# Optimization experiments

Hardware: AMD Instinct MI355X
Metric: run time of the kernel (lower is better)

Reference implementation:

```python
"""One inference step of a 1-layer hybrid chunk-causal streaming encoder (Hymba-style parallel head groups).

Each layer is a single pre-RMSNorm mixer sub-layer. One combined input projection feeds two head groups:
  A) sliding-window GQA (16 q heads, 4 kv heads, head_dim 64) with QK-norm, NoPE and learned per-head
     attention sinks. The window of 128 frames is rounded to whole chunks: a frame in chunk c reads chunks c-2, c-1, c.
  B) GLA linear attention (4 heads, key dim 128, value dim 256) with a low-rank sigmoid forget gate
     (rank 16, temperature 16) and a per-token causal recurrence, evaluated in chunks of 64.
Each branch output is multiplied by its own SiLU gate path, the two are concatenated, and one output
projection is added to the residual stream.

Inputs:
  x_prompt  (BATCH, SEQ, D_MODEL)          first SEQ frames of BATCH new streams
  x_sample  (DEC_BATCH, DEC_SEQ, D_MODEL)  next frames of DEC_BATCH running streams (positions PAST_LEN..)
  cache_k, cache_v (DEPTH, DEC_BATCH, ATT_CACHE, N_KV, HEAD_DIM)  rolling window of the last
                   min(WINDOW, PAST_LEN) post-QK-norm keys / values
  state_gla (DEPTH, DEC_BATCH, N_GLA, GLA_DK, GLA_DV)  GLA recurrent state after PAST_LEN frames
  weights (leading DEPTH axis).

Returns the tuple:
  (y_prompt      (BATCH, SEQ, D_MODEL),
   y_sample      (DEC_BATCH, DEC_SEQ, D_MODEL),
   win_k_prompt  (DEPTH, BATCH, ATT_CACHE, N_KV, HEAD_DIM),
   win_v_prompt  (DEPTH, BATCH, ATT_CACHE, N_KV, HEAD_DIM),
   gla_prompt    (DEPTH, BATCH, N_GLA, GLA_DK, GLA_DV),
   win_k_sample  (DEPTH, DEC_BATCH, ATT_CACHE, N_KV, HEAD_DIM),
   win_v_sample  (DEPTH, DEC_BATCH, ATT_CACHE, N_KV, HEAD_DIM),
   gla_sample    (DEPTH, DEC_BATCH, N_GLA, GLA_DK, GLA_DV))
"""
import jax, jax.numpy as jnp
from jax import lax
import numpy as np

D_MODEL = 2048
BATCH = 8
SEQ = 4096
DEPTH = 1
DEC_BATCH = 16
DEC_SEQ = 16
PAST_LEN = 4096

CHUNK = 64
WINDOW = 128
WIN_CHUNKS = WINDOW // CHUNK
ATT_WIDTH = D_MODEL // 2
GLA_WIDTH = D_MODEL - ATT_WIDTH
HEAD_DIM = 64
N_HEADS = ATT_WIDTH // HEAD_DIM
N_KV = 4
GQA_REP = N_HEADS // N_KV
N_GLA = 4
GLA_DV = GLA_WIDTH // N_GLA
GLA_DK = GLA_DV // 2
GLA_KW = N_GLA * GLA_DK
GATE_RANK = 16
GATE_TAU = 16.0
EPS = 1e-6
ATT_SCALE = HEAD_DIM ** -0.5
ATT_CACHE = min(WINDOW, PAST_LEN)
IN_SIZES = (ATT_WIDTH, N_KV * HEAD_DIM, N_KV * HEAD_DIM, ATT_WIDTH,
            GLA_KW, GLA_KW, GLA_WIDTH, GLA_WIDTH, GATE_RANK)
IN_TOTAL = sum(IN_SIZES)
SPLITS = tuple(int(s) for s in np.cumsum(IN_SIZES)[:-1])


def rmsnorm(x, g):
    xf = x.astype(jnp.float32)
    y = xf * lax.rsqrt(jnp.mean(xf * xf, axis=-1, keepdims=True) + EPS)
    return (y * g.astype(jnp.float32)).astype(x.dtype)


def sink_softmax(s, sink):
    m = jnp.maximum(jnp.max(s, axis=-1, keepdims=True), sink)
    e = jnp.exp(s - m)
    return e / (jnp.sum(e, axis=-1, keepdims=True) + jnp.exp(sink - m))


def branch_inputs(x, norm_g, w_in, w_gate_up, b_gate, q_norm_g, k_norm_g):
    B, T, _ = x.shape
    xn = rmsnorm(x, norm_g)
    h = xn @ w_in
    qa, ka, va, ga, qg, kg, vg, gg, lr = jnp.split(h, SPLITS, axis=-1)
    qa = rmsnorm(qa.reshape(B, T, N_HEADS, HEAD_DIM), q_norm_g)
    ka = rmsnorm(ka.reshape(B, T, N_KV, HEAD_DIM), k_norm_g)
    va = va.reshape(B, T, N_KV, HEAD_DIM)
    qg = qg.reshape(B, T, N_GLA, GLA_DK) * (GLA_DK ** -0.5)
    kg = kg.reshape(B, T, N_GLA, GLA_DK)
    vg = vg.reshape(B, T, N_GLA, GLA_DV)
    log_a = jax.nn.log_sigmoid((lr @ w_gate_up + b_gate).astype(jnp.float32)) / GATE_TAU
    log_a = log_a.reshape(B, T, N_GLA, GLA_DK)
    return qa, ka, va, ga, qg, kg, vg, gg, log_a


def swa_prompt(q, k, v, sinks):
    B, S = q.shape[:2]
    n = S // CHUNK
    L = (WIN_CHUNKS + 1) * CHUNK
    qb = q.reshape(B, n, CHUNK, N_KV, GQA_REP, HEAD_DIM).astype(jnp.float32)
    pad = ((0, 0), (WINDOW, 0), (0, 0), (0, 0))
    kp = jnp.pad(k, pad).reshape(B, n + WIN_CHUNKS, CHUNK, N_KV, HEAD_DIM)
    vp = jnp.pad(v, pad).reshape(B, n + WIN_CHUNKS, CHUNK, N_KV, HEAD_DIM)
    kband = jnp.concatenate([kp[:, i:i + n] for i in range(WIN_CHUNKS + 1)], axis=2)
    vband = jnp.concatenate([vp[:, i:i + n] for i in range(WIN_CHUNKS + 1)], axis=2)
    key_pos = jnp.arange(n)[:, None] * CHUNK - WINDOW + jnp.arange(L)[None, :]
    valid = key_pos >= 0
    s = jnp.einsum('bnqgrd,bnkgd->bngrqk', qb, kband.astype(jnp.float32)) * ATT_SCALE
    s = jnp.where(valid[None, :, None, None, None, :], s, -jnp.inf)
    sink = sinks.astype(jnp.float32).reshape(N_KV, GQA_REP)[None, None, :, :, None, None]
    p = sink_softmax(s, sink)
    o = jnp.einsum('bngrqk,bnkgd->bnqgrd', p.astype(v.dtype), vband)
    return o.reshape(B, S, ATT_WIDTH)


def swa_sample(q, k_new, v_new, cache_k, cache_v, sinks):
    B, T = q.shape[:2]
    keys = jnp.concatenate([cache_k.astype(k_new.dtype), k_new], axis=1)
    vals = jnp.concatenate([cache_v.astype(v_new.dtype), v_new], axis=1)
    qg = q.reshape(B, T, N_KV, GQA_REP, HEAD_DIM).astype(jnp.float32)
    s = jnp.einsum('btgrd,bsgd->bgrts', qg, keys.astype(jnp.float32)) * ATT_SCALE
    sink = sinks.astype(jnp.float32).reshape(N_KV, GQA_REP)[None, :, :, None, None]
    p = sink_softmax(s, sink)
    o = jnp.einsum('bgrts,bsgd->btgrd', p.astype(vals.dtype), vals).reshape(B, T, ATT_WIDTH)
    return o, keys[:, -ATT_CACHE:], vals[:, -ATT_CACHE:]


def gla_scan(q, k, v, log_a, s0):
    B, T, H, _ = q.shape
    blk = min(CHUNK, T)
    n = T // blk

    def blocks(a):
        return jnp.moveaxis(a.astype(jnp.float32).reshape(B, n, blk, H, a.shape[-1]), 1, 0)

    causal = jnp.tril(jnp.ones((blk, blk), dtype=bool))

    def step(S, inp):
        qc, kc, vc, ac = inp
        bcum = jnp.cumsum(ac, axis=1)
        diff = bcum[:, :, None] - bcum[:, None, :]
        decay = jnp.exp(jnp.where(causal[None, :, :, None, None], diff, -jnp.inf))
        att = jnp.einsum('bijhd,bjhd->bhij', qc[:, :, None] * decay, kc)
        o = (jnp.einsum('bhij,bjhe->bihe', att, vc)
             + jnp.einsum('bihd,bhde->bihe', qc * jnp.exp(bcum), S))
        blast = bcum[:, -1]
        S = (jnp.exp(blast)[..., None] * S
             + jnp.einsum('bjhd,bjhe->bhde', kc * jnp.exp(blast[:, None] - bcum), vc))
        return S, o

    S, o = lax.scan(step, s0.astype(jnp.float32), (blocks(q), blocks(k), blocks(v), blocks(log_a)))
    o = jnp.moveaxis(o, 0, 1).reshape(B, T, H, v.shape[-1])
    return o, S


def merge(x, o_attn, ga, o_gla, gg, gla_norm_g, w_out):
    B, T, _ = x.shape
    o_gla = rmsnorm(o_gla.astype(x.dtype), gla_norm_g).reshape(B, T, GLA_WIDTH)
    mix = jnp.concatenate([o_attn * jax.nn.silu(ga), o_gla * jax.nn.silu(gg)], axis=-1)
    return x + mix @ w_out


def setup_inputs(seed: int = 0) -> dict:
    key = jax.random.key(seed)
    ks = jax.random.split(key, 16)
    f32 = jnp.float32
    nrm = jax.random.normal
    return {
        "x_prompt": nrm(ks[0], (BATCH, SEQ, D_MODEL), f32),
        "x_sample": nrm(ks[1], (DEC_BATCH, DEC_SEQ, D_MODEL), f32),
        "cache_k": nrm(ks[2], (DEPTH, DEC_BATCH, ATT_CACHE, N_KV, HEAD_DIM), f32),
        "cache_v": nrm(ks[3], (DEPTH, DEC_BATCH, ATT_CACHE, N_KV, HEAD_DIM), f32),
        "state_gla": nrm(ks[4], (DEPTH, DEC_BATCH, N_GLA, GLA_DK, GLA_DV), f32) * 0.5,
        "norm_g": 1.0 + 0.02 * nrm(ks[5], (DEPTH, D_MODEL), f32),
        "w_in": nrm(ks[6], (DEPTH, D_MODEL, IN_TOTAL), f32) * D_MODEL ** -0.5,
        "w_gate_up": nrm(ks[7], (DEPTH, GATE_RANK, GLA_KW), f32) * GATE_RANK ** -0.5,
        "b_gate": 0.1 * nrm(ks[8], (DEPTH, GLA_KW), f32),
        "q_norm_g": 1.0 + 0.02 * nrm(ks[9], (DEPTH, HEAD_DIM), f32),
        "k_norm_g": 1.0 + 0.02 * nrm(ks[10], (DEPTH, HEAD_DIM), f32),
        "sinks": 0.5 * nrm(ks[11], (DEPTH, N_HEADS), f32),
        "gla_norm_g": 1.0 + 0.02 * nrm(ks[12], (DEPTH, GLA_DV), f32),
        "w_out": nrm(ks[13], (DEPTH, ATT_WIDTH + GLA_WIDTH, D_MODEL), f32) * (ATT_WIDTH + GLA_WIDTH) ** -0.5,
    }


def reference(x_prompt, x_sample, cache_k, cache_v, state_gla, norm_g, w_in, w_gate_up, b_gate,
              q_norm_g, k_norm_g, sinks, gla_norm_g, w_out):
    h_p, h_s = x_prompt, x_sample
    pk, pv, ps, sk, sv, ss = [], [], [], [], [], []
    for l in range(DEPTH):
        qa, ka, va, ga, qg, kg, vg, gg, la = branch_inputs(
            h_p, norm_g[l], w_in[l], w_gate_up[l], b_gate[l], q_norm_g[l], k_norm_g[l])
        oa = swa_prompt(qa, ka, va, sinks[l])
        s0 = jnp.zeros((h_p.shape[0], N_GLA, GLA_DK, GLA_DV), jnp.float32)
        og, sg = gla_scan(qg, kg, vg, la, s0)
        h_p = merge(h_p, oa, ga, og, gg, gla_norm_g[l], w_out[l])
        pk.append(ka[:, -ATT_CACHE:])
        pv.append(va[:, -ATT_CACHE:])
        ps.append(sg.astype(state_gla.dtype))
        qa, ka, va, ga, qg, kg, vg, gg, la = branch_inputs(
            h_s, norm_g[l], w_in[l], w_gate_up[l], b_gate[l], q_norm_g[l], k_norm_g[l])
        oa, nk, nv = swa_sample(qa, ka, va, cache_k[l], cache_v[l], sinks[l])
        og, sg = gla_scan(qg, kg, vg, la, state_gla[l])
        h_s = merge(h_s, oa, ga, og, gg, gla_norm_g[l], w_out[l])
        sk.append(nk)
        sv.append(nv)
        ss.append(sg.astype(state_gla.dtype))
    return (h_p, h_s, jnp.stack(pk), jnp.stack(pv), jnp.stack(ps), jnp.stack(sk), jnp.stack(sv), jnp.stack(ss))
```

## Files before the change

### kernel.hip

```cpp
#include <hip/hip_runtime.h>
#include <hip/hip_cooperative_groups.h>
#include <cstdio>
#include <cstdint>
namespace cg = cooperative_groups;
namespace pg8 {
#define PG8_LAS __attribute__((address_space(3)))
typedef unsigned short bf16_t;
typedef short bf16x8 __attribute__((ext_vector_type(8)));
typedef float f32x4 __attribute__((ext_vector_type(4)));
typedef unsigned u32x4 __attribute__((ext_vector_type(4)));
constexpr int BM = 256, BK = 64, HALF = 128, HTB = HALF * BK * 2  , STAGE_BYTES = 8 * HTB, NXCD = 8, WGM = 8;

__host__ __device__ __forceinline__ int lds_byte(int r, int c) { const int st = (r >> 4) * 2 + (c >> 5), rr = r & 15, cc = c & 31, ob = rr * 64 + cc * 2; return st * 1024 + (ob ^ (((ob >> 9) & 1) << 5)); }
__host__ __device__ __forceinline__ void stage_rc(int b, int& R, int& C) { const int st = b / 1024, sb = b % 1024, swz = sb ^ (((sb >> 9) & 1) << 5); R = (st >> 1) * 16 + swz / 64; C = (st & 1) * 32 + (swz % 64) / 2; }
__host__ __device__ __forceinline__ int perm32(int rho) { const int n = rho >> 4, i = rho & 15; return 8 * (i >> 2) + 4 * n + (i & 3); }

struct Unit { int pm, pn; };
struct Gemm { const bf16_t* A; const bf16_t* Bt; int M, N, K; };

struct StaticOrder {
    int nM, nN, nwg, G, c;
    __host__ __device__ void init(int M, int N, int G_, int c_) { nM = M / BM; nN = N / BM; nwg = nM * nN; G = G_; c = c_; }
    __host__ __device__ bool next(int i, Unit& u) const {
        const long L = (long)i * G + c; if (L >= nwg) return false;
        int wgid = (int)L; { const int q = nwg / NXCD, r = nwg % NXCD, xcd = wgid % NXCD, off = wgid / NXCD; wgid = (xcd < r ? xcd * (q + 1) : r * (q + 1) + (xcd - r) * q) + off; }
        const int nig = WGM * nN, gid = wgid / nig, fm = gid * WGM, gsz = (nM - fm) < WGM ? (nM - fm) : WGM;
        u.pm = fm + ((wgid % nig) % gsz); u.pn = (wgid % nig) / gsz; return true;
    }
    __device__ __forceinline__ void a_ready(const Unit&) const {}
    __device__ __forceinline__ void done(const Unit&) const {}
};

__device__ __forceinline__ unsigned cvt_pk_bf16(float lo, float hi) { unsigned r; asm volatile("v_cvt_pk_bf16_f32 %0, %1, %2" : "=v"(r) : "v"(lo), "v"(hi)); return r; }
struct EpiH {
    static constexpr bool PERM = true, AFTER_DRAIN = false;
    bf16_t* O; int ldc;
    __device__ __forceinline__ void operator()(const f32x4 (&acc)[2][2][4][2], const Unit& u, int wr, int wc, int fr, int fq) const {
        const int row0 = u.pm * BM + wr * 64 + fr, col0 = u.pn * BM + wc * 32 + 8 * fq;
#pragma unroll
        for (int ai = 0; ai < 2; ++ai)
#pragma unroll
            for (int m = 0; m < 4; ++m) { bf16_t* rowp = O + (size_t)(row0 + ai * HALF + m * 16) * ldc + col0;
#pragma unroll
                for (int bj = 0; bj < 2; ++bj) { const f32x4 v0 = acc[ai][bj][m][0], v1 = acc[ai][bj][m][1];
                    u32x4 w; w.x = cvt_pk_bf16(v0[0], v0[1]); w.y = cvt_pk_bf16(v0[2], v0[3]); w.z = cvt_pk_bf16(v1[0], v1[1]); w.w = cvt_pk_bf16(v1[2], v1[3]);
                    *(u32x4*)(rowp + bj * HALF) = w; } }
    }
};
struct EpiRes {
    static constexpr bool PERM = false, AFTER_DRAIN = false;
    const float* xa; const float* xb; float* C; int split_pm;
    __device__ __forceinline__ void operator()(const f32x4 (&acc)[2][2][4][2], const Unit& u, int wr, int wc, int fr, int fq) const {
        const int lrow0 = wr * 64 + fr, col0 = u.pn * BM + wc * 32 + 4 * fq;
        const float* xt = (u.pm < split_pm) ? xa + (size_t)u.pm * BM * 2048 : xb + (size_t)(u.pm - split_pm) * BM * 2048;
        float* ct = C + (size_t)u.pm * BM * 2048;
#pragma unroll
        for (int ai = 0; ai < 2; ++ai)
#pragma unroll
            for (int m = 0; m < 4; ++m) { const size_t off = (size_t)(lrow0 + ai * HALF + m * 16) * 2048 + col0;
#pragma unroll
                for (int bj = 0; bj < 2; ++bj)
#pragma unroll
                    for (int n = 0; n < 2; ++n) *(f32x4*)(ct + off + bj * HALF + n * 16) = acc[ai][bj][m][n] + *(const f32x4*)(xt + off + bj * HALF + n * 16); }
    }
};
template <class Epi, class Sched, bool ALIGN_EPI = false, bool SP2 = false>
__device__ __forceinline__ void gemm_phase(PG8_LAS unsigned char* lds, const Gemm g, const Sched& S, const Epi& E) {
    const int tid = threadIdx.x, wid = __builtin_amdgcn_readfirstlane(tid >> 6), lane = tid & 63, wr = wid >> 2, wc = wid & 3, fr = lane & 15, fq = lane >> 4;
    const int K = g.K, nt = K / BK;
    unsigned voffA[2], voffB[2];
#pragma unroll
    for (int i = 0; i < 2; ++i) { int R, C; stage_rc(tid * 16 + i * 8192, R, C); const int Rb = Epi::PERM ? ((R & ~31) + perm32(R & 31)) : R;
        voffA[i] = (unsigned)(R * K + C) * 2u; voffB[i] = (unsigned)(Rb * K + C) * 2u; }
    const size_t kstep = (size_t)(BK * 2);
    const size_t hstep = (size_t)HALF * K * 2;
    const size_t tstep = 2 * hstep;
    const unsigned ldsw = (unsigned)wid * 1024u;
    const int aoff = lds_byte(wr * 64 + fr, fq * 8), boff = lds_byte(wc * 32 + fr, fq * 8);
#define PG8_SA(b, h) (((b) * 2 + (h)) * HTB)
#define PG8_SB(b, h) ((4 + (b) * 2 + (h)) * HTB)
#define PG8_STAGE(bufoff, gbase, voff) do { _Pragma("unroll") for (int _i = 0; _i < 2; ++_i) \
        __builtin_amdgcn_global_load_lds((const unsigned*)((const char*)(gbase) + (voff)[_i]), (PG8_LAS unsigned*)(lds + (bufoff) + ldsw + _i * 8192), 16, 0, 0); } while (0)
#define PG8_LDA(dst, b, h) do { _Pragma("unroll") for (int m = 0; m < 4; ++m) _Pragma("unroll") for (int k = 0; k < 2; ++k) dst[m][k] = *(const PG8_LAS bf16x8*)(lds + PG8_SA(b, h) + aoff + m * 2048 + k * 1024); } while (0)
#define PG8_LDB(dst, b, h) do { _Pragma("unroll") for (int n = 0; n < 2; ++n) _Pragma("unroll") for (int k = 0; k < 2; ++k) dst[n][k] = *(const PG8_LAS bf16x8*)(lds + PG8_SB(b, h) + boff + n * 2048 + k * 1024); } while (0)
#define PG8_MMA(ai, bj, At, Bt) do { __builtin_amdgcn_s_setprio(1); _Pragma("unroll") for (int m = 0; m < 4; ++m) _Pragma("unroll") for (int n = 0; n < 2; ++n) _Pragma("unroll") for (int k = 0; k < 2; ++k) \
        acc[ai][bj][m][n] = __builtin_amdgcn_mfma_f32_16x16x32_bf16(Bt[n][k], At[m][k], acc[ai][bj][m][n], 0, 0, 0); __builtin_amdgcn_s_setprio(0); } while (0)
#define PG8_WAIT_V(n) asm volatile("s_waitcnt vmcnt(" #n ")" ::: "memory")
#define PG8_WAIT_L(n) asm volatile("s_waitcnt lgkmcnt(" #n ")" ::: "memory")
#define PG8_BAR __builtin_amdgcn_s_barrier()
#define PG8_SCHED __builtin_amdgcn_sched_barrier(0)
    Unit cur, nxt; int ui = 0;
    if (!S.next(0, cur)) return;
    f32x4 acc[2][2][4][2];
#pragma unroll
    for (int a = 0; a < 2; ++a)
#pragma unroll
        for (int b = 0; b < 2; ++b)
#pragma unroll
            for (int m = 0; m < 4; ++m)
#pragma unroll
                for (int n = 0; n < 2; ++n) acc[a][b][m][n] = (f32x4){0.f, 0.f, 0.f, 0.f};
    bf16x8 At[4][2], B0[2][2], B1[2][2];
    const char* cA = (const char*)g.A + (size_t)cur.pm * tstep; const char* cB = (const char*)g.Bt + (size_t)cur.pn * tstep;
    S.a_ready(cur);
    if constexpr (SP2) {
        PG8_STAGE(PG8_SB(0, 0), cB, voffB); PG8_STAGE(PG8_SB(0, 1), cB + hstep, voffB); PG8_STAGE(PG8_SA(0, 0), cA, voffA); PG8_STAGE(PG8_SA(0, 1), cA + hstep, voffA);
        if (wr == 1) PG8_BAR;
        PG8_WAIT_V(2); PG8_BAR;
        PG8_STAGE(PG8_SB(1, 0), cB + kstep, voffB); PG8_STAGE(PG8_SA(1, 0), cA + kstep, voffA); PG8_STAGE(PG8_SB(1, 1), cB + hstep + kstep, voffB);
        PG8_WAIT_V(6); PG8_BAR;
    } else {
        PG8_STAGE(PG8_SB(0, 0), cB, voffB); PG8_STAGE(PG8_SA(0, 0), cA, voffA); PG8_STAGE(PG8_SB(0, 1), cB + hstep, voffB); PG8_STAGE(PG8_SA(0, 1), cA + hstep, voffA);
        if (wr == 1) PG8_BAR;
        PG8_WAIT_V(4); PG8_BAR;
        PG8_STAGE(PG8_SB(1, 0), cB + kstep, voffB); PG8_STAGE(PG8_SA(1, 0), cA + kstep, voffA); PG8_STAGE(PG8_SB(1, 1), cB + hstep + kstep, voffB);
        PG8_WAIT_V(6); PG8_BAR;
    }
    for (;;) {
        const bool has_next = S.next(ui + 1, nxt);
        const char* nA = has_next ? (const char*)g.A + (size_t)nxt.pm * tstep : cA; const char* nB = has_next ? (const char*)g.Bt + (size_t)nxt.pn * tstep : cB;
        for (int t = 0; t < nt; t += 2) {
            const bool last = (t == nt - 2);
            const char* a1 = cA + (size_t)(t + 1) * kstep;
            const char* a2 = last ? nA : cA + (size_t)(t + 2) * kstep; const char* b2 = last ? nB : cB + (size_t)(t + 2) * kstep;
            const char* a3 = a2 + kstep; const char* b3 = b2 + kstep;
            if (last && has_next) S.a_ready(nxt);
            if constexpr (SP2) {
            PG8_LDB(B0, 0, 0); PG8_LDB(B1, 0, 1); PG8_SCHED; PG8_LDA(At, 0, 0); PG8_STAGE(PG8_SA(1, 1), a1 + hstep, voffA);
            PG8_WAIT_V(8); PG8_WAIT_L(0); PG8_BAR; PG8_MMA(0, 0, At, B0); PG8_MMA(0, 1, At, B1); PG8_BAR; PG8_SCHED;
            PG8_LDA(At, 0, 1); PG8_STAGE(PG8_SB(0, 0), b2, voffB); PG8_STAGE(PG8_SB(0, 1), b2 + hstep, voffB); PG8_STAGE(PG8_SA(0, 0), a2, voffA);
            PG8_WAIT_V(8); PG8_WAIT_L(0); PG8_BAR; PG8_MMA(1, 0, At, B0); PG8_MMA(1, 1, At, B1); PG8_BAR; PG8_SCHED;
            PG8_LDB(B0, 1, 0); PG8_LDB(B1, 1, 1); PG8_SCHED; PG8_LDA(At, 1, 0); PG8_STAGE(PG8_SA(0, 1), a2 + hstep, voffA);
            PG8_WAIT_V(8); PG8_WAIT_L(0); PG8_BAR; PG8_MMA(0, 0, At, B0); PG8_MMA(0, 1, At, B1); PG8_BAR; PG8_SCHED;
            PG8_LDA(At, 1, 1); PG8_STAGE(PG8_SB(1, 0), b3, voffB); PG8_STAGE(PG8_SB(1, 1), b3 + hstep, voffB); PG8_STAGE(PG8_SA(1, 0), a3, voffA);
            PG8_WAIT_V(8); PG8_WAIT_L(0); PG8_BAR; PG8_MMA(1, 0, At, B0); PG8_MMA(1, 1, At, B1); PG8_BAR; PG8_SCHED;
            } else {
            PG8_LDB(B0, 0, 0); PG8_SCHED; PG8_LDA(At, 0, 0); PG8_STAGE(PG8_SA(1, 1), a1 + hstep, voffA);
            PG8_WAIT_L(8); PG8_BAR; PG8_WAIT_L(0); PG8_MMA(0, 0, At, B0); PG8_BAR; PG8_SCHED;
            PG8_LDB(B1, 0, 1); PG8_STAGE(PG8_SB(0, 0), b2, voffB);
            PG8_BAR; PG8_WAIT_L(0); PG8_MMA(0, 1, At, B1); PG8_BAR;
            PG8_LDA(At, 0, 1); PG8_STAGE(PG8_SA(0, 0), a2, voffA);
            PG8_BAR; PG8_WAIT_L(0); PG8_MMA(1, 0, At, B0); PG8_BAR; PG8_SCHED;
            PG8_STAGE(PG8_SB(0, 1), b2 + hstep, voffB);
            PG8_WAIT_V(6); PG8_BAR; PG8_MMA(1, 1, At, B1); PG8_BAR;
            PG8_LDB(B0, 1, 0); PG8_SCHED; PG8_LDA(At, 1, 0); PG8_STAGE(PG8_SA(0, 1), a2 + hstep, voffA);
            PG8_WAIT_L(8); PG8_BAR; PG8_WAIT_L(0); PG8_MMA(0, 0, At, B0); PG8_BAR; PG8_SCHED;
            PG8_LDB(B1, 1, 1); PG8_STAGE(PG8_SB(1, 0), b3, voffB);
            PG8_BAR; PG8_WAIT_L(0); PG8_MMA(0, 1, At, B1); PG8_BAR;
            PG8_LDA(At, 1, 1); PG8_STAGE(PG8_SA(1, 0), a3, voffA);
            PG8_BAR; PG8_WAIT_L(0); PG8_MMA(1, 0, At, B0); PG8_BAR; PG8_SCHED;
            PG8_STAGE(PG8_SB(1, 1), b3 + hstep, voffB);
            PG8_WAIT_V(6); PG8_BAR; PG8_MMA(1, 1, At, B1); PG8_BAR;
            }
        }
        if constexpr (ALIGN_EPI) { if (wr == 0) PG8_BAR; }
        if constexpr (!Epi::AFTER_DRAIN) { E(acc, cur, wr, wc, fr, fq); S.done(cur); }
        if (!has_next) break;
#pragma unroll
        for (int a = 0; a < 2; ++a)
#pragma unroll
            for (int b = 0; b < 2; ++b)
#pragma unroll
                for (int m = 0; m < 4; ++m)
#pragma unroll
                    for (int n = 0; n < 2; ++n) acc[a][b][m][n] = (f32x4){0.f, 0.f, 0.f, 0.f};
        cur = nxt; cA = nA; cB = nB; ++ui;
        if constexpr (ALIGN_EPI) { if (wr == 1) PG8_BAR; }
    }
    PG8_WAIT_V(0);
    if constexpr (!ALIGN_EPI) { if (wr == 0) PG8_BAR; }
    PG8_BAR;
    if constexpr (Epi::AFTER_DRAIN) { E.fused(acc, cur, wr, wc, fr, fq, lds, wid, lane); S.done(cur); }
#undef PG8_SA
#undef PG8_SB
#undef PG8_STAGE
#undef PG8_LDA
#undef PG8_LDB
#undef PG8_MMA
#undef PG8_WAIT_V
#undef PG8_WAIT_L
#undef PG8_BAR
#undef PG8_SCHED
}
}
#define LAS __attribute__((address_space(3)))
#define DI __device__ __forceinline__
typedef unsigned short bf16;
typedef short bf16x8 __attribute__((ext_vector_type(8)));
typedef float f32x4 __attribute__((ext_vector_type(4)));
typedef float f32x16 __attribute__((ext_vector_type(16)));
typedef unsigned u32x4 __attribute__((ext_vector_type(4)));
typedef unsigned u32x2 __attribute__((ext_vector_type(2)));
typedef float f32x2_t __attribute__((ext_vector_type(2)));
typedef __bf16 bf16x2_t __attribute__((ext_vector_type(2)));

constexpr int DM = 2048, NB = 8, SEQL = 4096, DECB = 16, DECS = 16;
constexpr int MP = NB * SEQL, MS = DECB * DECS, MT = MP + MS;
constexpr int NIN = 5648, LDH = 5888;
constexpr int C_QA = 0, C_KA = 1024, C_VA = 1280, C_GA = 1536, C_QG = 2560, C_KG = 3072, C_VG = 3584, C_GG = 4608, C_LR = 5632;
constexpr float EPS = 1e-6f;
constexpr size_t MiB = 1u << 20;
constexpr size_t WS_WG = 0, WS_WO = 24 * MiB, WS_XB = 32 * MiB, WS_MIX = 161 * MiB, WS_H = 290 * MiB, WS_L = 662 * MiB, WS_D = 694 * MiB, WS_END = 695 * MiB;
static_assert(WS_H + (size_t)MT * LDH * 2 <= WS_L && (size_t)LDH * DM * 2 <= WS_WO && WS_XB + (size_t)MT * DM * 2 <= WS_MIX && WS_MIX + (size_t)MT * DM * 2 <= WS_H, "ws map");
constexpr size_t O_YP = 0, O_YS = (size_t)MP * DM, O_WKP = O_YS + (size_t)MS * DM, O_WVP = O_WKP + 262144, O_GP = O_WVP + 262144,
                 O_WKS = O_GP + 1048576, O_WVS = O_WKS + 524288, O_GS = O_WVS + 524288, O_END = O_GS + 2097152;
constexpr int LDS_BYTES = 147456;
constexpr int NTHREADS = 512;

struct Params {
    const float *x_p, *x_s, *cache_k, *cache_v, *state, *norm_g, *w_in, *w_gu, *b_gate, *qng, *kng, *sinks, *gng, *w_out;
    float* out; unsigned char* ws;
};

DI unsigned pk2(float lo, float hi) { f32x2_t v = {lo, hi}; bf16x2_t b = __builtin_convertvector(v, bf16x2_t); return __builtin_bit_cast(unsigned, b); }
DI float bflo(unsigned u) { return __uint_as_float(u << 16); }
DI float bfhi(unsigned u) { return __uint_as_float(u & 0xffff0000u); }
DI float wave_sum(float v) {
#pragma unroll
    for (int o = 1; o < 64; o <<= 1) v += __shfl_xor(v, o);
    return v;
}
DI float silu(float x) { return x / (1.f + __expf(-x)); }
#define MFMA32(a, b, c) __builtin_amdgcn_mfma_f32_32x32x16_bf16((a), (b), (c), 0, 0, 0)
DI f32x16 zero16() { f32x16 z;
#pragma unroll
    for (int i = 0; i < 16; ++i) z[i] = 0.f;
    return z; }
template <int S> DI bf16x8 pack_step(const f32x16& x) {
    u32x4 p; p.x = pk2(x[8 * S + 0], x[8 * S + 1]); p.y = pk2(x[8 * S + 2], x[8 * S + 3]); p.z = pk2(x[8 * S + 4], x[8 * S + 5]); p.w = pk2(x[8 * S + 6], x[8 * S + 7]);
    return __builtin_bit_cast(bf16x8, p);
}
DI bf16x8 lds_b128(LAS const unsigned char* p) { return *(LAS const bf16x8*)p; }
DI bf16x8 lds_2xb64(LAS const unsigned char* p0, LAS const unsigned char* p1) {
    const u32x2 a = *(LAS const u32x2*)p0, b = *(LAS const u32x2*)p1; u32x4 r; r.x = a.x; r.y = a.y; r.z = b.x; r.w = b.y; return __builtin_bit_cast(bf16x8, r);
}

DI void p0_transpose_item(const float* W, const float* rs, int K, int N, bf16* WT, LAS float* scr, int item, int lane) {
    const int nblk = (N + 31) / 32, kb = item / nblk, nb = item % nblk, k0 = 64 * kb, n0 = 32 * nb;
#pragma unroll 8
    for (int i = 0; i < 32; ++i) { const int kk = 2 * i + (lane >> 5), n = n0 + (lane & 31);
        float v = (n < N) ? W[(size_t)(k0 + kk) * N + n] : 0.f; if (rs) v *= rs[k0 + kk];
        scr[kk * 33 + (lane & 31)] = v; }
    asm volatile("s_waitcnt lgkmcnt(0)" ::: "memory");
    const int c = lane & 7;
#pragma unroll
    for (int j = 0; j < 4; ++j) { const int n = (lane >> 3) + 8 * j; LAS const float* s = scr + (8 * c) * 33 + n;
        u32x4 o; o.x = pk2(s[0 * 33], s[1 * 33]); o.y = pk2(s[2 * 33], s[3 * 33]); o.z = pk2(s[4 * 33], s[5 * 33]); o.w = pk2(s[6 * 33], s[7 * 33]);
        *(u32x4*)(WT + (size_t)(n0 + n) * K + k0 + 8 * c) = o; }
    asm volatile("s_waitcnt lgkmcnt(0)" ::: "memory");
}
DI void p0_prologue(const Params& P, LAS unsigned char* lds, int tid) {
    const int lane = tid & 63, wave = tid >> 6, G = gridDim.x;
    const int gw = blockIdx.x * 8 + wave, NGW = G * 8;
    LAS float* scr = (LAS float*)(lds + wave * 16384);
    bf16* WG = (bf16*)(P.ws + WS_WG); bf16* WO = (bf16*)(P.ws + WS_WO); bf16* XB = (bf16*)(P.ws + WS_XB);
    constexpr int I_IN = (DM / 64) * ((NIN + 31) / 32), I_OUT = (DM / 64) * (DM / 32);
    for (int it = gw; it < I_IN + I_OUT; it += NGW) {
        if (it < I_IN) p0_transpose_item(P.w_in, P.norm_g, DM, NIN, WG, scr, it, lane);
        else p0_transpose_item(P.w_out, nullptr, DM, DM, WO, scr, it - I_IN, lane);
    }
    { const size_t n16 = (size_t)(LDH - 5664) * DM * 2 / 16; u32x4* z = (u32x4*)(WG + (size_t)5664 * DM);
      for (size_t i = (size_t)blockIdx.x * NTHREADS + tid; i < n16; i += (size_t)G * NTHREADS) z[i] = (u32x4){0u, 0u, 0u, 0u}; }
    for (int r = gw; r < MT; r += NGW) {
        const float* src = (r < MP) ? P.x_p + (size_t)r * DM : P.x_s + (size_t)(r - MP) * DM;
        const f32x4* xr = (const f32x4*)src + lane;
        f32x4 v[8]; float s = 0.f;
#pragma unroll
        for (int j = 0; j < 8; ++j) { v[j] = xr[64 * j]; s += (v[j].x * v[j].x + v[j].y * v[j].y) + (v[j].z * v[j].z + v[j].w * v[j].w); }
        const float rstd = rsqrtf(wave_sum(s) * (1.f / DM) + EPS);
        u32x2* o8 = (u32x2*)(XB + (size_t)r * DM) + lane;
#pragma unroll
        for (int j = 0; j < 8; ++j) { u32x2 w; w.x = pk2(v[j].x * rstd, v[j].y * rstd); w.y = pk2(v[j].z * rstd, v[j].w * rstd); o8[64 * j] = w; }
    }
}
DI void load8_h(const bf16* p, float (&v)[8]) { const u32x4 r = *(const u32x4*)p; v[0] = bflo(r.x); v[1] = bfhi(r.x); v[2] = bflo(r.y); v[3] = bfhi(r.y); v[4] = bflo(r.z); v[5] = bfhi(r.z); v[6] = bflo(r.w); v[7] = bfhi(r.w); }
DI void load8_f(const float* p, float (&v)[8]) { const f32x4 a = *(const f32x4*)p, b = *(const f32x4*)(p + 4); v[0] = a.x; v[1] = a.y; v[2] = a.z; v[3] = a.w; v[4] = b.x; v[5] = b.y; v[6] = b.z; v[7] = b.w; }
DI void store8_f(float* p, const float (&v)[8]) { *(f32x4*)p = (f32x4){v[0], v[1], v[2], v[3]}; *(f32x4*)(p + 4) = (f32x4){v[4], v[5], v[6], v[7]}; }
DI void norm8(float (&v)[8], const float* g, int part, float extra) {
    float ss = 0.f;
#pragma unroll
    for (int i = 0; i < 8; ++i) ss += v[i] * v[i];
    ss += __shfl_xor(ss, 1); ss += __shfl_xor(ss, 2); ss += __shfl_xor(ss, 4);
    const float rs = rsqrtf(ss * (1.f / 64.f) + EPS) * extra;
    const f32x4 g0 = *(const f32x4*)(g + part * 8), g1 = *(const f32x4*)(g + part * 8 + 4);
    v[0] *= rs * g0.x; v[1] *= rs * g0.y; v[2] *= rs * g0.z; v[3] *= rs * g0.w; v[4] *= rs * g1.x; v[5] *= rs * g1.y; v[6] *= rs * g1.z; v[7] *= rs * g1.w;
}
DI void win_items(const Params& P, int tid) {
    const bf16* H = (const bf16*)(P.ws + WS_H);
    const int ngrp = 4096 + 8192;
    for (int gt = blockIdx.x * NTHREADS + tid; gt < ((ngrp * 8 + 63) & ~63); gt += gridDim.x * NTHREADS) {
        int grp = gt >> 3; const int part = gt & 7; const bool act = grp < ngrp; if (!act) grp = 0;
        float kv[8], vv[8]; float* ok; float* ov; bool do_norm = true;
        if (grp < 4096) { const int b = grp >> 9, j = (grp >> 2) & 127, g = grp & 3; const size_t hrow = (size_t)b * SEQL + (SEQL - 128) + j;
            load8_h(H + hrow * LDH + C_KA + g * 64 + part * 8, kv); load8_h(H + hrow * LDH + C_VA + g * 64 + part * 8, vv);
            const size_t o = ((size_t)(b * 128 + j) * 4 + g) * 64 + part * 8; ok = P.out + O_WKP + o; ov = P.out + O_WVP + o; }
        else { const int s = grp - 4096, b = s >> 9, j = (s >> 2) & 127, g = s & 3;
            const size_t o = ((size_t)(b * 128 + j) * 4 + g) * 64 + part * 8; ok = P.out + O_WKS + o; ov = P.out + O_WVS + o;
            if (j < 112) { const size_t ci = ((size_t)(b * 128 + j + 16) * 4 + g) * 64 + part * 8; load8_f(P.cache_k + ci, kv); load8_f(P.cache_v + ci, vv); do_norm = false; }
            else { const size_t hrow = (size_t)MP + b * DECS + (j - 112);
                load8_h(H + hrow * LDH + C_KA + g * 64 + part * 8, kv); load8_h(H + hrow * LDH + C_VA + g * 64 + part * 8, vv); } }
        float kn[8];
#pragma unroll
        for (int i = 0; i < 8; ++i) kn[i] = kv[i];
        norm8(kn, P.kng, part, 1.f);
        if (do_norm) {
#pragma unroll
            for (int i = 0; i < 8; ++i) kv[i] = kn[i]; }
        if (act) { store8_f(ok, kv); store8_f(ov, vv); }
    }
}

constexpr int AK_STRIDE = 144, AV_STRIDE = 400, AO_STRIDE = 144;
constexpr int A_K_OFF = 0, A_V_OFF = 192 * AK_STRIDE  , A_O_OFF = A_V_OFF + 64 * AV_STRIDE  , A_END = A_O_OFF + 8 * 32 * AO_STRIDE  ;
static_assert(A_END <= LDS_BYTES, "attention LDS");
DI void att_unit(const Params& P, LAS unsigned char* lds, int tid, int u) {
    asm volatile("" : "+v"(tid));
    const bf16* H = (const bf16*)(P.ws + WS_H); bf16* MIX = (bf16*)(P.ws + WS_MIX);
    const int lane = tid & 63, w = tid >> 6, r32 = lane & 31, hh = lane >> 5;
    const bool sample = u >= 2048;
    int b, c, g; if (!sample) { b = u >> 8; c = (u >> 2) & 63; g = u & 3; } else { const int v = u - 2048; b = v >> 2; c = 0; g = v & 3; }
    const int j_lo = sample ? 0 : ((c >= 2) ? 0 : (2 - c) * 64), j_hi = sample ? 144 : 192;
    const size_t krow0 = sample ? (size_t)MP + b * DECS - 128 : (size_t)b * SEQL + (size_t)(c - 2) * 64;
#pragma unroll
    for (int i = 0; i < 3; ++i) { const int p = tid + NTHREADS * i, key = p >> 3, part = p & 7;
        const bool valid = key >= j_lo && key < j_hi, cached = sample && key < 128;
        float kv[8];
#pragma unroll
        for (int e = 0; e < 8; ++e) kv[e] = 0.f;
        if (valid) { if (cached) load8_f(P.cache_k + ((size_t)(b * 128 + key) * 4 + g) * 64 + part * 8, kv); else load8_h(H + (krow0 + key) * LDH + C_KA + g * 64 + part * 8, kv); }
        float kn[8];
#pragma unroll
        for (int e = 0; e < 8; ++e) kn[e] = kv[e];
        norm8(kn, P.kng, part, 1.f);
        if (!cached) {
#pragma unroll
            for (int e = 0; e < 8; ++e) kv[e] = kn[e]; }
        u32x4 o; o.x = pk2(kv[0], kv[1]); o.y = pk2(kv[2], kv[3]); o.z = pk2(kv[4], kv[5]); o.w = pk2(kv[6], kv[7]);
        *(LAS u32x4*)(lds + A_K_OFF + key * AK_STRIDE + part * 16) = o; }
#pragma unroll
    for (int it = 0; it < 2; ++it) { const int q = tid + NTHREADS * it;
        if (q < 768) { const int kp = q % 96, part = q / 96; float v0[8], v1[8];
#pragma unroll
            for (int e = 0; e < 8; ++e) { v0[e] = 0.f; v1[e] = 0.f; }
            const int k0 = 2 * kp, k1 = 2 * kp + 1;
            if (k0 >= j_lo && k0 < j_hi) { if (sample && k0 < 128) load8_f(P.cache_v + ((size_t)(b * 128 + k0) * 4 + g) * 64 + part * 8, v0); else load8_h(H + (krow0 + k0) * LDH + C_VA + g * 64 + part * 8, v0); }
            if (k1 >= j_lo && k1 < j_hi) { if (sample && k1 < 128) load8_f(P.cache_v + ((size_t)(b * 128 + k1) * 4 + g) * 64 + part * 8, v1); else load8_h(H + (krow0 + k1) * LDH + C_VA + g * 64 + part * 8, v1); }
#pragma unroll
            for (int e = 0; e < 8; ++e) *(LAS unsigned*)(lds + A_V_OFF + (8 * part + e) * AV_STRIDE + kp * 4) = pk2(v0[e], v1[e]); } }
    const int r = w >> 1, th = w & 1, tl = 32 * th + r32, hq = g * 4 + r;
    const bool qvalid = sample ? (tl < DECS) : true;
    const size_t qrow = sample ? (size_t)MP + b * DECS + (qvalid ? tl : 0) : (size_t)b * SEQL + (size_t)c * 64 + tl;
    bf16x8 qf[4];
    { float qv[4][8]; float ss = 0.f;
#pragma unroll
      for (int s = 0; s < 4; ++s) { load8_h(H + qrow * LDH + C_QA + hq * 64 + 16 * s + 8 * hh, qv[s]);
#pragma unroll
          for (int e = 0; e < 8; ++e) ss += qv[s][e] * qv[s][e]; }
      ss += __shfl_xor(ss, 32);
      const float rs = rsqrtf(ss * (1.f / 64.f) + EPS) * 0.125f;
#pragma unroll
      for (int s = 0; s < 4; ++s) { const f32x4 g0 = *(const f32x4*)(P.qng + 16 * s + 8 * hh), g1 = *(const f32x4*)(P.qng + 16 * s + 8 * hh + 4);
          u32x4 o; o.x = pk2(qv[s][0] * rs * g0.x, qv[s][1] * rs * g0.y); o.y = pk2(qv[s][2] * rs * g0.z, qv[s][3] * rs * g0.w);
          o.z = pk2(qv[s][4] * rs * g1.x, qv[s][5] * rs * g1.y); o.w = pk2(qv[s][6] * rs * g1.z, qv[s][7] * rs * g1.w); qf[s] = __builtin_bit_cast(bf16x8, o); } }
    const float sink = P.sinks[hq];
    __syncthreads();
    f32x16 oacc[2]; oacc[0] = zero16(); oacc[1] = zero16();
    float m = sink, l = 0.f;
#pragma unroll
    for (int t = 0; t < 6; ++t) {
        if (32 * t + 32 > j_lo && 32 * t < j_hi) {
            f32x16 a = zero16();
#pragma unroll
            for (int s = 0; s < 4; ++s) a = MFMA32(lds_b128(lds + A_K_OFF + (32 * t + r32) * AK_STRIDE + (16 * s + 8 * hh) * 2), qf[s], a);
            float tm = -INFINITY;
#pragma unroll
            for (int e = 0; e < 16; ++e) { const int key = 32 * t + 8 * (e >> 2) + 4 * hh + (e & 3); const bool ok = key >= j_lo && key < j_hi;
                a[e] = ok ? a[e] : -INFINITY; tm = fmaxf(tm, a[e]); }
            tm = fmaxf(tm, __shfl_xor(tm, 32));
            const float mn = fmaxf(m, tm), sc = __expf(m - mn); m = mn;
            float ls = 0.f;
#pragma unroll
            for (int e = 0; e < 16; ++e) { const float p = __expf(a[e] - m); a[e] = p; ls += p; }
            l = l * sc + ls;
#pragma unroll
            for (int e = 0; e < 16; ++e) { oacc[0][e] *= sc; oacc[1][e] *= sc; }
            const bf16x8 p0 = pack_step<0>(a), p1 = pack_step<1>(a);
#pragma unroll
            for (int dt = 0; dt < 2; ++dt) {
                LAS const unsigned char* vb = lds + A_V_OFF + (32 * dt + r32) * AV_STRIDE + (32 * t + 4 * hh) * 2;
                oacc[dt] = MFMA32(lds_2xb64(vb, vb + 16), p0, oacc[dt]);
                oacc[dt] = MFMA32(lds_2xb64(vb + 32, vb + 48), p1, oacc[dt]);
            }
        }
    }
    l += __shfl_xor(l, 32);
    l += __expf(sink - m);
    const float inv_l = 1.f / l;
    LAS unsigned char* ost = lds + A_O_OFF + w * 32 * AO_STRIDE;
#pragma unroll
    for (int dt = 0; dt < 2; ++dt)
#pragma unroll
        for (int q4 = 0; q4 < 4; ++q4) { u32x2 o; o.x = pk2(oacc[dt][4 * q4] * inv_l, oacc[dt][4 * q4 + 1] * inv_l); o.y = pk2(oacc[dt][4 * q4 + 2] * inv_l, oacc[dt][4 * q4 + 3] * inv_l);
            *(LAS u32x2*)(ost + r32 * AO_STRIDE + (32 * dt + 8 * q4 + 4 * hh) * 2) = o; }
    __syncthreads();
#pragma unroll
    for (int it = 0; it < 4; ++it) { const int row = (lane >> 3) + 8 * it, part = lane & 7, t2 = 32 * th + row;
        const bool ok = sample ? (t2 < DECS) : true;
        if (ok) { const size_t hrow = sample ? (size_t)MP + b * DECS + t2 : (size_t)b * SEQL + (size_t)c * 64 + t2;
            const u32x4 ov = *(LAS const u32x4*)(ost + row * AO_STRIDE + part * 16);
            float gv[8]; load8_h(H + hrow * LDH + C_GA + hq * 64 + part * 8, gv);
            u32x4 o; o.x = pk2(bflo(ov.x) * silu(gv[0]), bfhi(ov.x) * silu(gv[1])); o.y = pk2(bflo(ov.y) * silu(gv[2]), bfhi(ov.y) * silu(gv[3]));
            o.z = pk2(bflo(ov.z) * silu(gv[4]), bfhi(ov.z) * silu(gv[5])); o.w = pk2(bflo(ov.w) * silu(gv[6]), bfhi(ov.w) * silu(gv[7]));
            *(u32x4*)(MIX + hrow * DM + hq * 64 + part * 8) = o; } }
}
constexpr int GQ_STRIDE = 272, GT_STRIDE = 144, GO_STRIDE = 528;
constexpr int G_QD = 0, G_KD = G_QD + 64 * GQ_STRIDE  , G_KT = G_KD + 64 * GQ_STRIDE  , G_VT = G_KT + 128 * GT_STRIDE  ,
              G_ATT = G_VT + 256 * GT_STRIDE  , G_OST = G_ATT + 64 * GT_STRIDE  , G_SEG = G_OST + 64 * GO_STRIDE  , G_DV = G_SEG + 8 * 128 * 4  , G_END = G_DV + 512;
static_assert(G_END <= LDS_BYTES, "GLA LDS");
template <bool FULL>
DI void gla_run(const Params& P, LAS unsigned char* lds, int tid, int kind, int item) {
    asm volatile("" : "+v"(tid));
    const bf16* H = (const bf16*)(P.ws + WS_H); bf16* MIX = (bf16*)(P.ws + WS_MIX);
    float* LBUF = (float*)(P.ws + WS_L); float* DBUF = (float*)(P.ws + WS_D);
    const int lane = tid & 63, w = tid >> 6, r32 = lane & 31, hh = lane >> 5;
    const bool sample = kind == 2;
    const int grp = sample ? 0 : (item & 7), bh = sample ? item : (item >> 3);
    const int b = bh >> 2, hd = bh & 3;
    const int c_begin = sample ? 0 : 8 * grp, nchunks = sample ? 1 : 8, T = sample ? DECS : 64;
    const size_t row0 = sample ? (size_t)MP + b * DECS : (size_t)b * SEQL;
    const int dp = lane, d0 = 2 * dp;
    float wg0[16], wg1[16];
#pragma unroll
    for (int r = 0; r < 16; ++r) { const f32x2_t t2 = *(const f32x2_t*)(P.w_gu + (size_t)r * 512 + hd * 128 + d0); wg0[r] = t2.x; wg1[r] = t2.y; }
    const f32x2_t bg = *(const f32x2_t*)(P.b_gate + hd * 128 + d0);
    f32x16 S[4];
#pragma unroll
    for (int mt = 0; mt < 4; ++mt) S[mt] = zero16();
    if (sample) { const float* sp = P.state + ((size_t)bh * 128) * 256 + 32 * w + r32;
#pragma unroll
        for (int mt = 0; mt < 4; ++mt)
#pragma unroll
            for (int e = 0; e < 16; ++e) S[mt][e] = sp[(size_t)(32 * mt + 8 * (e >> 2) + 4 * hh + (e & 3)) * 256]; }
    else if (FULL) {
        for (int gp = 0; gp < grp; ++gp) { const float* lp = LBUF + ((size_t)(bh * 8 + gp) * 128) * 256 + 32 * w + r32; const float* dpv = DBUF + (size_t)(bh * 8 + gp) * 128;
#pragma unroll
            for (int mt = 0; mt < 4; ++mt)
#pragma unroll
                for (int q4 = 0; q4 < 4; ++q4) { const f32x4 d4 = *(const f32x4*)(dpv + 32 * mt + 8 * q4 + 4 * hh);
#pragma unroll
                    for (int e = 0; e < 4; ++e) S[mt][4 * q4 + e] = S[mt][4 * q4 + e] * d4[e] + lp[(size_t)(32 * mt + 8 * q4 + 4 * hh + e) * 256]; } } }
    float gt0 = 0.f, gt1 = 0.f;
    LAS float* seg = (LAS float*)(lds + G_SEG); LAS float* dvec = (LAS float*)(lds + G_DV);
    for (int c = c_begin; c < c_begin + nchunks; ++c) {
        const size_t rowb = row0 + (size_t)c * 64;
        float cs0[8], cs1[8]; unsigned qraw[8], kraw[8];
        float run0 = 0.f, run1 = 0.f;
#pragma unroll
        for (int i = 0; i < 8; ++i) { const int t = 8 * w + i; const bool tv = t < T;
            float la0 = 0.f, la1 = 0.f; qraw[i] = 0u; kraw[i] = 0u;
            if (tv) { const bf16* hr = H + (rowb + t) * LDH;
                float lr[16]; { float a[8], bb[8]; load8_h(hr + C_LR, a); load8_h(hr + C_LR + 8, bb);
#pragma unroll
                    for (int e = 0; e < 8; ++e) { lr[e] = a[e]; lr[8 + e] = bb[e]; } }
                float z0 = bg.x, z1 = bg.y;
#pragma unroll
                for (int r = 0; r < 16; ++r) { z0 += lr[r] * wg0[r]; z1 += lr[r] * wg1[r]; }
                la0 = (fminf(z0, 0.f) - __logf(1.f + __expf(-fabsf(z0)))) * (1.f / 16.f);
                la1 = (fminf(z1, 0.f) - __logf(1.f + __expf(-fabsf(z1)))) * (1.f / 16.f);
                if (FULL) qraw[i] = *(const unsigned*)(hr + C_QG + hd * 128 + d0); kraw[i] = *(const unsigned*)(hr + C_KG + hd * 128 + d0); }
            run0 += la0; run1 += la1; cs0[i] = run0; cs1[i] = run1; }
        seg[w * 128 + d0] = run0; seg[w * 128 + d0 + 1] = run1;
        u32x4 vraw[2][2];
#pragma unroll
        for (int it = 0; it < 2; ++it) { const int unit = tid + NTHREADS * it, tp = unit & 31, dvb = unit >> 5;
#pragma unroll
            for (int k = 0; k < 2; ++k) { const int t = 2 * tp + k; vraw[it][k] = (u32x4){0u, 0u, 0u, 0u};
                if (t < T) vraw[it][k] = *(const u32x4*)(H + (rowb + t) * LDH + C_VG + hd * 256 + 8 * dvb); } }
        __syncthreads();
        float pre0 = 0.f, pre1 = 0.f, tot0 = 0.f, tot1 = 0.f;
#pragma unroll
        for (int ww = 0; ww < 8; ++ww) { const f32x2_t sv = *(LAS const f32x2_t*)(seg + ww * 128 + d0); tot0 += sv.x; tot1 += sv.y; if (ww < w) { pre0 += sv.x; pre1 += sv.y; } }
        if (w == 0) { dvec[d0] = __expf(tot0); dvec[d0 + 1] = __expf(tot1); }
        gt0 += tot0; gt1 += tot1;
        unsigned ko0[4], ko1[4];
#pragma unroll
        for (int i = 0; i < 8; ++i) { const int t = 8 * w + i;
            const float bc0 = pre0 + cs0[i], bc1 = pre1 + cs1[i];
            const float q0 = bflo(qraw[i]), q1 = bfhi(qraw[i]), k0 = bflo(kraw[i]), k1 = bfhi(kraw[i]);
            const float e0 = __expf(bc0), e1 = __expf(bc1);
            if (FULL) { *(LAS unsigned*)(lds + G_QD + t * GQ_STRIDE + dp * 4) = pk2(q0 * e0 * 0.08838834764831845f, q1 * e1 * 0.08838834764831845f);
                *(LAS unsigned*)(lds + G_KD + t * GQ_STRIDE + dp * 4) = pk2(k0 * __expf(-bc0), k1 * __expf(-bc1)); }
            const float o0 = k0 * __expf(tot0 - bc0), o1 = k1 * __expf(tot1 - bc1);
            if (i & 1) { ko0[i >> 1] = pk2(__uint_as_float(ko0[i >> 1]), o0); ko1[i >> 1] = pk2(__uint_as_float(ko1[i >> 1]), o1); }
            else { ko0[i >> 1] = __float_as_uint(o0); ko1[i >> 1] = __float_as_uint(o1); } }
        *(LAS u32x4*)(lds + G_KT + d0 * GT_STRIDE + w * 16) = (u32x4){ko0[0], ko0[1], ko0[2], ko0[3]};
        *(LAS u32x4*)(lds + G_KT + (d0 + 1) * GT_STRIDE + w * 16) = (u32x4){ko1[0], ko1[1], ko1[2], ko1[3]};
#pragma unroll
        for (int it = 0; it < 2; ++it) { const int unit = tid + NTHREADS * it, tp = unit & 31, dvb = unit >> 5;
            const u32x4 a = vraw[it][0], bq = vraw[it][1];
            LAS unsigned char* vb = lds + G_VT + (8 * dvb) * GT_STRIDE + tp * 4;
            *(LAS unsigned*)(vb + 0 * GT_STRIDE) = (a.x & 0xffffu) | (bq.x << 16); *(LAS unsigned*)(vb + 1 * GT_STRIDE) = (a.x >> 16) | (bq.x & 0xffff0000u);
            *(LAS unsigned*)(vb + 2 * GT_STRIDE) = (a.y & 0xffffu) | (bq.y << 16); *(LAS unsigned*)(vb + 3 * GT_STRIDE) = (a.y >> 16) | (bq.y & 0xffff0000u);
            *(LAS unsigned*)(vb + 4 * GT_STRIDE) = (a.z & 0xffffu) | (bq.z << 16); *(LAS unsigned*)(vb + 5 * GT_STRIDE) = (a.z >> 16) | (bq.z & 0xffff0000u);
            *(LAS unsigned*)(vb + 6 * GT_STRIDE) = (a.w & 0xffffu) | (bq.w << 16); *(LAS unsigned*)(vb + 7 * GT_STRIDE) = (a.w >> 16) | (bq.w & 0xffff0000u); }
        __syncthreads();
        if (FULL) {
        if (w < 3) { const int it = (w >= 1), jt = (w == 2);
            f32x16 a = zero16();
#pragma unroll
            for (int s = 0; s < 8; ++s) a = MFMA32(lds_b128(lds + G_KD + (32 * jt + r32) * GQ_STRIDE + (16 * s + 8 * hh) * 2), lds_b128(lds + G_QD + (32 * it + r32) * GQ_STRIDE + (16 * s + 8 * hh) * 2), a);
            const int i = 32 * it + r32;
#pragma unroll
            for (int q4 = 0; q4 < 4; ++q4) { float v[4];
#pragma unroll
                for (int e = 0; e < 4; ++e) { const int j = 32 * jt + 8 * q4 + 4 * hh + e; v[e] = (j <= i) ? a[4 * q4 + e] : 0.f; }
                *(LAS u32x2*)(lds + G_ATT + i * GT_STRIDE + (32 * jt + 8 * q4 + 4 * hh) * 2) = (u32x2){pk2(v[0], v[1]), pk2(v[2], v[3])}; } }
        else if (w == 3) {
#pragma unroll
            for (int q4 = 0; q4 < 4; ++q4) *(LAS u32x2*)(lds + G_ATT + r32 * GT_STRIDE + (32 + 8 * q4 + 4 * hh) * 2) = (u32x2){0u, 0u}; }
        __syncthreads();
        f32x16 oacc[2]; oacc[0] = zero16(); oacc[1] = zero16();
#pragma unroll
        for (int mt = 0; mt < 4; ++mt) {
            const bf16x8 s0 = pack_step<0>(S[mt]), s1 = pack_step<1>(S[mt]);
#pragma unroll
            for (int it = 0; it < 2; ++it) { LAS const unsigned char* qb = lds + G_QD + (32 * it + r32) * GQ_STRIDE + (32 * mt + 4 * hh) * 2;
                oacc[it] = MFMA32(s0, lds_2xb64(qb, qb + 16), oacc[it]);
                oacc[it] = MFMA32(s1, lds_2xb64(qb + 32, qb + 48), oacc[it]); } }
#pragma unroll
        for (int s = 0; s < 4; ++s) { const bf16x8 va = lds_b128(lds + G_VT + (32 * w + r32) * GT_STRIDE + (16 * s + 8 * hh) * 2);
#pragma unroll
            for (int it = 0; it < 2; ++it) oacc[it] = MFMA32(va, lds_b128(lds + G_ATT + (32 * it + r32) * GT_STRIDE + (16 * s + 8 * hh) * 2), oacc[it]); }
#pragma unroll
        for (int it = 0; it < 2; ++it)
#pragma unroll
            for (int q4 = 0; q4 < 4; ++q4)
                *(LAS u32x2*)(lds + G_OST + (32 * it + r32) * GO_STRIDE + (32 * w + 8 * q4 + 4 * hh) * 2) = (u32x2){pk2(oacc[it][4 * q4], oacc[it][4 * q4 + 1]), pk2(oacc[it][4 * q4 + 2], oacc[it][4 * q4 + 3])};
        }
#pragma unroll
        for (int mt = 0; mt < 4; ++mt) {
#pragma unroll
            for (int q4 = 0; q4 < 4; ++q4) { const f32x4 dv4 = *(LAS const f32x4*)(dvec + 32 * mt + 8 * q4 + 4 * hh);
                S[mt][4 * q4] *= dv4.x; S[mt][4 * q4 + 1] *= dv4.y; S[mt][4 * q4 + 2] *= dv4.z; S[mt][4 * q4 + 3] *= dv4.w; }
#pragma unroll
            for (int s = 0; s < 4; ++s) S[mt] = MFMA32(lds_b128(lds + G_KT + (32 * mt + r32) * GT_STRIDE + (16 * s + 8 * hh) * 2), lds_b128(lds + G_VT + (32 * w + r32) * GT_STRIDE + (16 * s + 8 * hh) * 2), S[mt]); }
        __syncthreads();
        if (FULL) {
        { const int i = tid >> 3, part = tid & 7; float ov[4][8]; float ss = 0.f;
#pragma unroll
          for (int q = 0; q < 4; ++q) { const u32x4 rv = *(LAS const u32x4*)(lds + G_OST + i * GO_STRIDE + (8 * q + part) * 16);
              ov[q][0] = bflo(rv.x); ov[q][1] = bfhi(rv.x); ov[q][2] = bflo(rv.y); ov[q][3] = bfhi(rv.y); ov[q][4] = bflo(rv.z); ov[q][5] = bfhi(rv.z); ov[q][6] = bflo(rv.w); ov[q][7] = bfhi(rv.w);
#pragma unroll
              for (int e = 0; e < 8; ++e) ss += ov[q][e] * ov[q][e]; }
          ss += __shfl_xor(ss, 1); ss += __shfl_xor(ss, 2); ss += __shfl_xor(ss, 4);
          const float rs = rsqrtf(ss * (1.f / 256.f) + EPS);
          if (i < T) { const size_t hrow = rowb + i;
#pragma unroll
              for (int q = 0; q < 4; ++q) { const int cq = 8 * q + part; float gv[8]; load8_h(H + hrow * LDH + C_GG + hd * 256 + cq * 8, gv);
                  const f32x4 n0 = *(const f32x4*)(P.gng + cq * 8), n1 = *(const f32x4*)(P.gng + cq * 8 + 4);
                  u32x4 o; o.x = pk2(ov[q][0] * rs * n0.x * silu(gv[0]), ov[q][1] * rs * n0.y * silu(gv[1])); o.y = pk2(ov[q][2] * rs * n0.z * silu(gv[2]), ov[q][3] * rs * n0.w * silu(gv[3]));
                  o.z = pk2(ov[q][4] * rs * n1.x * silu(gv[4]), ov[q][5] * rs * n1.y * silu(gv[5])); o.w = pk2(ov[q][6] * rs * n1.z * silu(gv[6]), ov[q][7] * rs * n1.w * silu(gv[7]));
                  *(u32x4*)(MIX + hrow * DM + 1024 + hd * 256 + cq * 8) = o; } } }
            }
    }
    if (!FULL || sample || grp == 7) {
        float* so = (!FULL ? LBUF + ((size_t)item * 128) * 256 : P.out + (sample ? O_GS : O_GP) + ((size_t)bh * 128) * 256) + 32 * w + r32;
#pragma unroll
        for (int mt = 0; mt < 4; ++mt)
#pragma unroll
            for (int e = 0; e < 16; ++e) so[(size_t)(32 * mt + 8 * (e >> 2) + 4 * hh + (e & 3)) * 256] = S[mt][e];
        if (!FULL && w == 0) { DBUF[(size_t)item * 128 + d0] = __expf(gt0); DBUF[(size_t)item * 128 + d0 + 1] = __expf(gt1); }
    }
    __syncthreads();
}
__global__ void __launch_bounds__(NTHREADS, 2) hymba_fwd(Params P) {
    extern __shared__ __attribute__((aligned(16))) unsigned char smem[];
    LAS unsigned char* lds = (LAS unsigned char*)smem;
    cg::grid_group grid = cg::this_grid();
    const int tid = threadIdx.x, G = gridDim.x, blk = blockIdx.x;
    bf16* WG = (bf16*)(P.ws + WS_WG); bf16* WO = (bf16*)(P.ws + WS_WO); bf16* XB = (bf16*)(P.ws + WS_XB); bf16* MIX = (bf16*)(P.ws + WS_MIX); bf16* H = (bf16*)(P.ws + WS_H);

    p0_prologue(P, lds, tid);
    grid.sync();

    { pg8::Gemm g{XB, WG, MT, LDH, DM}; pg8::StaticOrder S; S.init(MT, LDH, G, blk);
      pg8::EpiH E{H, LDH};
      pg8::gemm_phase<pg8::EpiH, pg8::StaticOrder, true, true>(lds, g, S, E); }
    grid.sync();

#pragma unroll 1
    for (int ph = 0; ph < 2; ++ph) {
        if (ph == 0) win_items(P, tid);
#pragma unroll 1
        for (int v = blk; v < 256; v += G) { const int grp = v >> 5, bh = v & 31;
            const int nfull = (ph == 0) ? ((grp == 7) ? 2 : 0) : 1;
#pragma unroll 1
            for (int k = 0; k < nfull; ++k) gla_run<true>(P, lds, tid, ph == 0 ? 2 : 1, ph == 0 ? 2 * bh + k : bh * 8 + grp);
            if (ph == 0 && grp < 7) gla_run<false>(P, lds, tid, 0, bh * 8 + grp); }
        int ub, us, ue;
        if (ph == 0) { const int A0 = (G >= 64) ? 32 : G, ib = blk - (G - A0); ub = (ib >= 0) ? ib : 96; us = A0; ue = 96; } else { ub = 96 + blk; us = G; ue = 2048 + 64; }
#pragma unroll 1
        for (int u = ub; u < ue; u += us) { att_unit(P, lds, tid, u); __syncthreads(); }
        grid.sync();
    }

    { pg8::Gemm g{MIX, WO, MT, DM, DM}; pg8::StaticOrder S; S.init(MT, DM, G, blk);
      pg8::EpiRes E{P.x_p, P.x_s, P.out, MP / 256};
      pg8::gemm_phase<pg8::EpiRes, pg8::StaticOrder, true, true>(lds, g, S, E); }
}

extern "C" void kernel_launch(void* const* d_in, const int* in_sizes, int n_in, void* d_out, int out_size, void* d_ws, size_t ws_size, hipStream_t stream) {
    static int grid_blocks = 0;
    if (grid_blocks == 0) {
        if (n_in != 14 || (size_t)out_size != O_END || ws_size < WS_END) { fprintf(stderr, "kernel_launch: unexpected shapes: n_in %d out %d ws %zu (need %zu)\n", n_in, out_size, ws_size, (size_t)WS_END); grid_blocks = -1; return; }
        int dev = 0, cus = 0, per_cu = 0;
        hipGetDevice(&dev);
        hipDeviceGetAttribute(&cus, hipDeviceAttributeMultiprocessorCount, dev);
        if (hipFuncSetAttribute((const void*)hymba_fwd, hipFuncAttributeMaxDynamicSharedMemorySize, LDS_BYTES) != hipSuccess) { fprintf(stderr, "kernel_launch: hipFuncSetAttribute failed\n"); grid_blocks = -1; return; }
        if (hipOccupancyMaxActiveBlocksPerMultiprocessor(&per_cu, (const void*)hymba_fwd, NTHREADS, LDS_BYTES) != hipSuccess || per_cu < 1) { fprintf(stderr, "kernel_launch: occupancy query says %d blocks per CU\n", per_cu); per_cu = 1; }
        (void)hipGetLastError();
        grid_blocks = cus;
        fprintf(stderr, "kernel_launch: %d CUs, %d blocks/CU by the occupancy query, grid %d\n", cus, per_cu, grid_blocks);
    }
    if (grid_blocks < 0) return;
    Params p{};
    p.x_p = (const float*)d_in[0]; p.x_s = (const float*)d_in[1]; p.cache_k = (const float*)d_in[2]; p.cache_v = (const float*)d_in[3]; p.state = (const float*)d_in[4];
    p.norm_g = (const float*)d_in[5]; p.w_in = (const float*)d_in[6]; p.w_gu = (const float*)d_in[7]; p.b_gate = (const float*)d_in[8]; p.qng = (const float*)d_in[9];
    p.kng = (const float*)d_in[10]; p.sinks = (const float*)d_in[11]; p.gng = (const float*)d_in[12]; p.w_out = (const float*)d_in[13];
    p.out = (float*)d_out; p.ws = (unsigned char*)d_ws;
    void* args[] = {&p};
    hipError_t e = hipLaunchCooperativeKernel((const void*)hymba_fwd, dim3(grid_blocks), dim3(NTHREADS), args, LDS_BYTES, stream);
    if (e != hipSuccess) fprintf(stderr, "kernel_launch: cooperative launch failed: %s (grid %d)\n", hipGetErrorString(e), grid_blocks);
}
```

Baseline: 1.553 ms.

## Split GLA into prep and scan phases and software-pipeline attention loads

Restructures the middle of the persistent kernel. GLA now has a prep pass that stores transposed keys and decay vectors in new workspace buffers, then one grid sync, then a scan pass that replaces the old two-phase local/full recomputation. The attention prompt units move to a new att_loop that issues the next unit's K/V/Q global loads while the current unit computes, and uses lighter LDS-only barriers. This is meant to remove redundant GLA work and one grid-wide sync, and to hide global-memory latency, at the cost of more LDS, more registers and extra workspace traffic.

```diff
diff --git a/kernel.hip b/kernel.hip
--- a/kernel.hip
+++ b/kernel.hip
@@ -66,7 +66,8 @@
 };
 template <class Epi, class Sched, bool ALIGN_EPI = false, bool SP2 = false>
 __device__ __forceinline__ void gemm_phase(PG8_LAS unsigned char* lds, const Gemm g, const Sched& S, const Epi& E) {
-    const int tid = threadIdx.x, wid = __builtin_amdgcn_readfirstlane(tid >> 6), lane = tid & 63, wr = wid >> 2, wc = wid & 3, fr = lane & 15, fq = lane >> 4;
+    int tid_ = threadIdx.x; asm volatile("" : "+v"(tid_));
+    const int tid = tid_, wid = __builtin_amdgcn_readfirstlane(tid >> 6), lane = tid & 63, wr = wid >> 2, wc = wid & 3, fr = lane & 15, fq = lane >> 4;
     const int K = g.K, nt = K / BK;
     unsigned voffA[2], voffB[2];
 #pragma unroll
@@ -200,11 +201,11 @@
 constexpr int C_QA = 0, C_KA = 1024, C_VA = 1280, C_GA = 1536, C_QG = 2560, C_KG = 3072, C_VG = 3584, C_GG = 4608, C_LR = 5632;
 constexpr float EPS = 1e-6f;
 constexpr size_t MiB = 1u << 20;
-constexpr size_t WS_WG = 0, WS_WO = 24 * MiB, WS_XB = 32 * MiB, WS_MIX = 161 * MiB, WS_H = 290 * MiB, WS_L = 662 * MiB, WS_D = 694 * MiB, WS_END = 695 * MiB;
+constexpr size_t WS_WG = 0, WS_WO = 24 * MiB, WS_XB = 32 * MiB, WS_MIX = 161 * MiB, WS_H = 290 * MiB, WS_L = 662 * MiB, WS_D = 694 * MiB, WS_KT = 695 * MiB, WS_DV = 728 * MiB, WS_END = 730 * MiB;
 static_assert(WS_H + (size_t)MT * LDH * 2 <= WS_L && (size_t)LDH * DM * 2 <= WS_WO && WS_XB + (size_t)MT * DM * 2 <= WS_MIX && WS_MIX + (size_t)MT * DM * 2 <= WS_H, "ws map");
 constexpr size_t O_YP = 0, O_YS = (size_t)MP * DM, O_WKP = O_YS + (size_t)MS * DM, O_WVP = O_WKP + 262144, O_GP = O_WVP + 262144,
                  O_WKS = O_GP + 1048576, O_WVS = O_WKS + 524288, O_GS = O_WVS + 524288, O_END = O_GS + 2097152;
-constexpr int LDS_BYTES = 147456;
+constexpr int LDS_BYTES = 155648;
 constexpr int NTHREADS = 512;
 
 struct Params {
@@ -221,6 +222,7 @@
     return v;
 }
 DI float silu(float x) { return x / (1.f + __expf(-x)); }
+#define BAR_LDS() do { asm volatile("s_waitcnt lgkmcnt(0)" ::: "memory"); __builtin_amdgcn_s_barrier(); asm volatile("" ::: "memory"); } while (0)
 #define MFMA32(a, b, c) __builtin_amdgcn_mfma_f32_32x32x16_bf16((a), (b), (c), 0, 0, 0)
 DI f32x16 zero16() { f32x16 z;
 #pragma unroll
@@ -413,98 +415,283 @@
             o.z = pk2(bflo(ov.z) * silu(gv[4]), bfhi(ov.z) * silu(gv[5])); o.w = pk2(bflo(ov.w) * silu(gv[6]), bfhi(ov.w) * silu(gv[7]));
             *(u32x4*)(MIX + hrow * DM + hq * 64 + part * 8) = o; } }
 }
+DI void att_loop(const Params& P, LAS unsigned char* lds, int tid, int begin, int step, int end) {
+    asm volatile("" : "+v"(tid));
+    const bf16* H = (const bf16*)(P.ws + WS_H); bf16* MIX = (bf16*)(P.ws + WS_MIX);
+    const int lane = tid & 63, w = tid >> 6, r32 = lane & 31, hh = lane >> 5;
+    const int r = w >> 1, th = w & 1, tl = 32 * th + r32;
+    u32x4 kraw[3], vraw[2][2], qraw[4];
+#define ATT_ISSUE(U) do { const int b_ = (U) >> 8, c_ = ((U) >> 2) & 63, g_ = (U) & 3; const int jlo_ = (c_ >= 2) ? 0 : (2 - c_) * 64; \
+        const size_t krow0_ = (size_t)b_ * SEQL + (size_t)(c_ - 2) * 64; \
+        _Pragma("unroll") for (int i_ = 0; i_ < 3; ++i_) { const int p_ = tid + NTHREADS * i_, key_ = p_ >> 3, part_ = p_ & 7; kraw[i_] = (u32x4){0u, 0u, 0u, 0u}; \
+            if (key_ >= jlo_) kraw[i_] = *(const u32x4*)(H + (krow0_ + key_) * LDH + C_KA + g_ * 64 + part_ * 8); } \
+        _Pragma("unroll") for (int it_ = 0; it_ < 2; ++it_) { const int q_ = tid + NTHREADS * it_, kp_ = q_ % 96, part_ = q_ / 96; \
+            vraw[it_][0] = (u32x4){0u, 0u, 0u, 0u}; vraw[it_][1] = (u32x4){0u, 0u, 0u, 0u}; \
+            if (q_ < 768 && 2 * kp_ >= jlo_) { vraw[it_][0] = *(const u32x4*)(H + (krow0_ + 2 * kp_) * LDH + C_VA + g_ * 64 + part_ * 8); \
+                vraw[it_][1] = *(const u32x4*)(H + (krow0_ + 2 * kp_ + 1) * LDH + C_VA + g_ * 64 + part_ * 8); } } \
+        { const size_t qrow_ = (size_t)b_ * SEQL + (size_t)c_ * 64 + tl; \
+          _Pragma("unroll") for (int s_ = 0; s_ < 4; ++s_) qraw[s_] = *(const u32x4*)(H + qrow_ * LDH + C_QA + (g_ * 4 + r) * 64 + 16 * s_ + 8 * hh); } } while (0)
+    if (begin < end) ATT_ISSUE(begin);
+    for (int u = begin; u < end; u += step) {
+        const int b = u >> 8, c = (u >> 2) & 63, g = u & 3, hq = g * 4 + r;
+        const int j_lo = (c >= 2) ? 0 : (2 - c) * 64; constexpr int j_hi = 192;
+#pragma unroll
+        for (int i = 0; i < 3; ++i) { const int p = tid + NTHREADS * i, key = p >> 3, part = p & 7;
+            float kv[8]; { const u32x4 rw = kraw[i]; kv[0] = bflo(rw.x); kv[1] = bfhi(rw.x); kv[2] = bflo(rw.y); kv[3] = bfhi(rw.y); kv[4] = bflo(rw.z); kv[5] = bfhi(rw.z); kv[6] = bflo(rw.w); kv[7] = bfhi(rw.w); }
+            norm8(kv, P.kng, part, 1.f);
+            u32x4 o; o.x = pk2(kv[0], kv[1]); o.y = pk2(kv[2], kv[3]); o.z = pk2(kv[4], kv[5]); o.w = pk2(kv[6], kv[7]);
+            *(LAS u32x4*)(lds + A_K_OFF + key * AK_STRIDE + part * 16) = o; }
+#pragma unroll
+        for (int it = 0; it < 2; ++it) { const int q = tid + NTHREADS * it;
+            if (q < 768) { const int kp = q % 96, part = q / 96; const u32x4 a = vraw[it][0], bq = vraw[it][1];
+                LAS unsigned char* vb = lds + A_V_OFF + (8 * part) * AV_STRIDE + kp * 4;
+                *(LAS unsigned*)(vb + 0 * AV_STRIDE) = (a.x & 0xffffu) | (bq.x << 16); *(LAS unsigned*)(vb + 1 * AV_STRIDE) = (a.x >> 16) | (bq.x & 0xffff0000u);
+                *(LAS unsigned*)(vb + 2 * AV_STRIDE) = (a.y & 0xffffu) | (bq.y << 16); *(LAS unsigned*)(vb + 3 * AV_STRIDE) = (a.y >> 16) | (bq.y & 0xffff0000u);
+                *(LAS unsigned*)(vb + 4 * AV_STRIDE) = (a.z & 0xffffu) | (bq.z << 16); *(LAS unsigned*)(vb + 5 * AV_STRIDE) = (a.z >> 16) | (bq.z & 0xffff0000u);
+                *(LAS unsigned*)(vb + 6 * AV_STRIDE) = (a.w & 0xffffu) | (bq.w << 16); *(LAS unsigned*)(vb + 7 * AV_STRIDE) = (a.w >> 16) | (bq.w & 0xffff0000u); } }
+        bf16x8 qf[4];
+        { float qv[4][8]; float ss = 0.f;
+#pragma unroll
+          for (int s = 0; s < 4; ++s) { const u32x4 rw = qraw[s]; qv[s][0] = bflo(rw.x); qv[s][1] = bfhi(rw.x); qv[s][2] = bflo(rw.y); qv[s][3] = bfhi(rw.y); qv[s][4] = bflo(rw.z); qv[s][5] = bfhi(rw.z); qv[s][6] = bflo(rw.w); qv[s][7] = bfhi(rw.w);
+#pragma unroll
+              for (int e = 0; e < 8; ++e) ss += qv[s][e] * qv[s][e]; }
+          ss += __shfl_xor(ss, 32);
+          const float rs = rsqrtf(ss * (1.f / 64.f) + EPS) * 0.125f;
+#pragma unroll
+          for (int s = 0; s < 4; ++s) { const f32x4 g0 = *(const f32x4*)(P.qng + 16 * s + 8 * hh), g1 = *(const f32x4*)(P.qng + 16 * s + 8 * hh + 4);
+              u32x4 o; o.x = pk2(qv[s][0] * rs * g0.x, qv[s][1] * rs * g0.y); o.y = pk2(qv[s][2] * rs * g0.z, qv[s][3] * rs * g0.w);
+              o.z = pk2(qv[s][4] * rs * g1.x, qv[s][5] * rs * g1.y); o.w = pk2(qv[s][6] * rs * g1.z, qv[s][7] * rs * g1.w); qf[s] = __builtin_bit_cast(bf16x8, o); } }
+        const float sink = P.sinks[hq];
+        u32x4 garaw[4];
+#pragma unroll
+        for (int it = 0; it < 4; ++it) { const int row = (lane >> 3) + 8 * it, part = lane & 7; const size_t hrow = (size_t)b * SEQL + (size_t)c * 64 + 32 * th + row;
+            garaw[it] = *(const u32x4*)(H + hrow * LDH + C_GA + hq * 64 + part * 8); }
+        if (u + step < end) ATT_ISSUE(u + step);
+        BAR_LDS();
+        f32x16 oacc[2]; oacc[0] = zero16(); oacc[1] = zero16();
+        float m = sink, l = 0.f;
+#pragma unroll
+        for (int t = 0; t < 6; ++t) {
+            if (32 * t + 32 > j_lo) {
+                f32x16 a = zero16();
+#pragma unroll
+                for (int s = 0; s < 4; ++s) a = MFMA32(lds_b128(lds + A_K_OFF + (32 * t + r32) * AK_STRIDE + (16 * s + 8 * hh) * 2), qf[s], a);
+                float tm = -INFINITY;
+#pragma unroll
+                for (int e = 0; e < 16; ++e) { const int key = 32 * t + 8 * (e >> 2) + 4 * hh + (e & 3); const bool ok = key >= j_lo && key < j_hi;
+                    a[e] = ok ? a[e] : -INFINITY; tm = fmaxf(tm, a[e]); }
+                tm = fmaxf(tm, __shfl_xor(tm, 32));
+                const float mn = fmaxf(m, tm), sc = __expf(m - mn); m = mn;
+                float ls = 0.f;
+#pragma unroll
+                for (int e = 0; e < 16; ++e) { const float p = __expf(a[e] - m); a[e] = p; ls += p; }
+                l = l * sc + ls;
+#pragma unroll
+                for (int e = 0; e < 16; ++e) { oacc[0][e] *= sc; oacc[1][e] *= sc; }
+                const bf16x8 p0 = pack_step<0>(a), p1 = pack_step<1>(a);
+#pragma unroll
+                for (int dt = 0; dt < 2; ++dt) {
+                    LAS const unsigned char* vb = lds + A_V_OFF + (32 * dt + r32) * AV_STRIDE + (32 * t + 4 * hh) * 2;
+                    oacc[dt] = MFMA32(lds_2xb64(vb, vb + 16), p0, oacc[dt]);
+                    oacc[dt] = MFMA32(lds_2xb64(vb + 32, vb + 48), p1, oacc[dt]);
+                }
+            }
+        }
+        l += __shfl_xor(l, 32);
+        l += __expf(sink - m);
+        const float inv_l = 1.f / l;
+        LAS unsigned char* ost = lds + A_O_OFF + w * 32 * AO_STRIDE;
+#pragma unroll
+        for (int dt = 0; dt < 2; ++dt)
+#pragma unroll
+            for (int q4 = 0; q4 < 4; ++q4) { u32x2 o; o.x = pk2(oacc[dt][4 * q4] * inv_l, oacc[dt][4 * q4 + 1] * inv_l); o.y = pk2(oacc[dt][4 * q4 + 2] * inv_l, oacc[dt][4 * q4 + 3] * inv_l);
+                *(LAS u32x2*)(ost + r32 * AO_STRIDE + (32 * dt + 8 * q4 + 4 * hh) * 2) = o; }
+        BAR_LDS();
+#pragma unroll
+        for (int it = 0; it < 4; ++it) { const int row = (lane >> 3) + 8 * it, part = lane & 7; const size_t hrow = (size_t)b * SEQL + (size_t)c * 64 + 32 * th + row;
+            const u32x4 ov = *(LAS const u32x4*)(ost + row * AO_STRIDE + part * 16); const u32x4 gr = garaw[it];
+            u32x4 o; o.x = pk2(bflo(ov.x) * silu(bflo(gr.x)), bfhi(ov.x) * silu(bfhi(gr.x))); o.y = pk2(bflo(ov.y) * silu(bflo(gr.y)), bfhi(ov.y) * silu(bfhi(gr.y)));
+            o.z = pk2(bflo(ov.z) * silu(bflo(gr.z)), bfhi(ov.z) * silu(bfhi(gr.z))); o.w = pk2(bflo(ov.w) * silu(bflo(gr.w)), bfhi(ov.w) * silu(bfhi(gr.w)));
+            *(u32x4*)(MIX + hrow * DM + hq * 64 + part * 8) = o; }
+    }
+#undef ATT_ISSUE
+    __syncthreads();
+}
 constexpr int GQ_STRIDE = 272, GT_STRIDE = 144, GO_STRIDE = 528;
 constexpr int G_QD = 0, G_KD = G_QD + 64 * GQ_STRIDE  , G_KT = G_KD + 64 * GQ_STRIDE  , G_VT = G_KT + 128 * GT_STRIDE  ,
-              G_ATT = G_VT + 256 * GT_STRIDE  , G_OST = G_ATT + 64 * GT_STRIDE  , G_SEG = G_OST + 64 * GO_STRIDE  , G_DV = G_SEG + 8 * 128 * 4  , G_END = G_DV + 512;
+              G_ATT = G_VT + 256 * GT_STRIDE  , G_OST = G_ATT + 64 * GT_STRIDE  , G_SEG = G_OST + 64 * GO_STRIDE  , G_DV = G_SEG + 8 * 128 * 4  ,
+              G_LR = G_DV + 512  , G_GN = G_LR + 4096  , G_WG = G_GN + 1024  , G_END = G_WG + 8192;
 static_assert(G_END <= LDS_BYTES, "GLA LDS");
-template <bool FULL>
-DI void gla_run(const Params& P, LAS unsigned char* lds, int tid, int kind, int item) {
+struct GlaItem { int sample, grp, bh, b, hd, c_begin, nchunks, T, cid0; size_t row0; };
+DI GlaItem gla_item(int item) {
+    GlaItem g; g.sample = item >= 256; g.grp = g.sample ? 0 : (item & 7); g.bh = g.sample ? item - 256 : (item >> 3); g.b = g.bh >> 2; g.hd = g.bh & 3;
+    g.c_begin = g.sample ? 0 : 8 * g.grp; g.nchunks = g.sample ? 1 : 8; g.T = g.sample ? DECS : 64;
+    g.row0 = g.sample ? (size_t)MP + g.b * DECS : (size_t)g.b * SEQL;
+    g.cid0 = g.sample ? 2048 + g.bh : (g.b * 64) * 4 + g.hd;
+    return g;
+}
+DI void gla_put_vt(LAS unsigned char* lds, int tid, const u32x4 (&vraw)[2][2]) {
+#pragma unroll
+    for (int it = 0; it < 2; ++it) { const int unit = tid + NTHREADS * it, tp = unit & 31, dvb = unit >> 5;
+        const u32x4 a = vraw[it][0], bq = vraw[it][1];
+        LAS unsigned char* vb = lds + G_VT + (8 * dvb) * GT_STRIDE + tp * 4;
+        *(LAS unsigned*)(vb + 0 * GT_STRIDE) = (a.x & 0xffffu) | (bq.x << 16); *(LAS unsigned*)(vb + 1 * GT_STRIDE) = (a.x >> 16) | (bq.x & 0xffff0000u);
+        *(LAS unsigned*)(vb + 2 * GT_STRIDE) = (a.y & 0xffffu) | (bq.y << 16); *(LAS unsigned*)(vb + 3 * GT_STRIDE) = (a.y >> 16) | (bq.y & 0xffff0000u);
+        *(LAS unsigned*)(vb + 4 * GT_STRIDE) = (a.z & 0xffffu) | (bq.z << 16); *(LAS unsigned*)(vb + 5 * GT_STRIDE) = (a.z >> 16) | (bq.z & 0xffff0000u);
+        *(LAS unsigned*)(vb + 6 * GT_STRIDE) = (a.w & 0xffffu) | (bq.w << 16); *(LAS unsigned*)(vb + 7 * GT_STRIDE) = (a.w >> 16) | (bq.w & 0xffff0000u); }
+}
+#define GLA_ISSUE_V(CH) do { const size_t rb_ = g.row0 + (size_t)(CH) * 64; \
+        _Pragma("unroll") for (int it_ = 0; it_ < 2; ++it_) { const int un_ = tid + NTHREADS * it_, tp_ = un_ & 31, dvb_ = un_ >> 5; \
+            _Pragma("unroll") for (int k_ = 0; k_ < 2; ++k_) { const int t_ = 2 * tp_ + k_; vraw[it_][k_] = (u32x4){0u, 0u, 0u, 0u}; \
+                if (t_ < g.T) vraw[it_][k_] = *(const u32x4*)(H + (rb_ + t_) * LDH + C_VG + g.hd * 256 + 8 * dvb_); } } } while (0)
+DI void gla_state_update(LAS unsigned char* lds, f32x16 (&S)[4], int w, int r32, int hh) {
+    LAS const float* dvec = (LAS const float*)(lds + G_DV);
+#pragma unroll
+    for (int mt = 0; mt < 4; ++mt) {
+#pragma unroll
+        for (int q4 = 0; q4 < 4; ++q4) { const f32x4 dv4 = *(LAS const f32x4*)(dvec + 32 * mt + 8 * q4 + 4 * hh);
+            S[mt][4 * q4] *= dv4.x; S[mt][4 * q4 + 1] *= dv4.y; S[mt][4 * q4 + 2] *= dv4.z; S[mt][4 * q4 + 3] *= dv4.w; }
+#pragma unroll
+        for (int s = 0; s < 4; ++s) S[mt] = MFMA32(lds_b128(lds + G_KT + (32 * mt + r32) * GT_STRIDE + (16 * s + 8 * hh) * 2), lds_b128(lds + G_VT + (32 * w + r32) * GT_STRIDE + (16 * s + 8 * hh) * 2), S[mt]); }
+}
+
+DI void gla_prep(const Params& P, LAS unsigned char* lds, int tid, int item) {
     asm volatile("" : "+v"(tid));
-    const bf16* H = (const bf16*)(P.ws + WS_H); bf16* MIX = (bf16*)(P.ws + WS_MIX);
+    bf16* H = (bf16*)(P.ws + WS_H); bf16* KT = (bf16*)(P.ws + WS_KT); float* DVB = (float*)(P.ws + WS_DV);
     float* LBUF = (float*)(P.ws + WS_L); float* DBUF = (float*)(P.ws + WS_D);
     const int lane = tid & 63, w = tid >> 6, r32 = lane & 31, hh = lane >> 5;
-    const bool sample = kind == 2;
-    const int grp = sample ? 0 : (item & 7), bh = sample ? item : (item >> 3);
-    const int b = bh >> 2, hd = bh & 3;
-    const int c_begin = sample ? 0 : 8 * grp, nchunks = sample ? 1 : 8, T = sample ? DECS : 64;
-    const size_t row0 = sample ? (size_t)MP + b * DECS : (size_t)b * SEQL;
+    const GlaItem g = gla_item(item);
+    const bool need_state = !g.sample && g.grp < 7;
     const int dp = lane, d0 = 2 * dp;
-    float wg0[16], wg1[16];
-#pragma unroll
-    for (int r = 0; r < 16; ++r) { const f32x2_t t2 = *(const f32x2_t*)(P.w_gu + (size_t)r * 512 + hd * 128 + d0); wg0[r] = t2.x; wg1[r] = t2.y; }
-    const f32x2_t bg = *(const f32x2_t*)(P.b_gate + hd * 128 + d0);
+    for (int i = tid; i < 16 * 32; i += NTHREADS) { const int r = i >> 5, c4 = i & 31; *(LAS f32x4*)(lds + G_WG + r * 512 + c4 * 16) = *(const f32x4*)(P.w_gu + (size_t)r * 512 + g.hd * 128 + c4 * 4); }
+    const f32x2_t bg = *(const f32x2_t*)(P.b_gate + g.hd * 128 + d0);
     f32x16 S[4];
 #pragma unroll
     for (int mt = 0; mt < 4; ++mt) S[mt] = zero16();
-    if (sample) { const float* sp = P.state + ((size_t)bh * 128) * 256 + 32 * w + r32;
-#pragma unroll
-        for (int mt = 0; mt < 4; ++mt)
-#pragma unroll
-            for (int e = 0; e < 16; ++e) S[mt][e] = sp[(size_t)(32 * mt + 8 * (e >> 2) + 4 * hh + (e & 3)) * 256]; }
-    else if (FULL) {
-        for (int gp = 0; gp < grp; ++gp) { const float* lp = LBUF + ((size_t)(bh * 8 + gp) * 128) * 256 + 32 * w + r32; const float* dpv = DBUF + (size_t)(bh * 8 + gp) * 128;
-#pragma unroll
-            for (int mt = 0; mt < 4; ++mt)
-#pragma unroll
-                for (int q4 = 0; q4 < 4; ++q4) { const f32x4 d4 = *(const f32x4*)(dpv + 32 * mt + 8 * q4 + 4 * hh);
-#pragma unroll
-                    for (int e = 0; e < 4; ++e) S[mt][4 * q4 + e] = S[mt][4 * q4 + e] * d4[e] + lp[(size_t)(32 * mt + 8 * q4 + 4 * hh + e) * 256]; } } }
     float gt0 = 0.f, gt1 = 0.f;
     LAS float* seg = (LAS float*)(lds + G_SEG); LAS float* dvec = (LAS float*)(lds + G_DV);
-    for (int c = c_begin; c < c_begin + nchunks; ++c) {
-        const size_t rowb = row0 + (size_t)c * 64;
-        float cs0[8], cs1[8]; unsigned qraw[8], kraw[8];
+    u32x4 lrp = (u32x4){0u, 0u, 0u, 0u}; unsigned qraw[8], kraw[8];
+#define GLA_ISSUE(CH) do { const size_t rb_ = g.row0 + (size_t)(CH) * 64; \
+        lrp = (u32x4){0u, 0u, 0u, 0u}; if (tid < 128 && (tid >> 1) < g.T) lrp = *(const u32x4*)(H + (rb_ + (tid >> 1)) * LDH + C_LR + (tid & 1) * 8); \
+        _Pragma("unroll") for (int i_ = 0; i_ < 8; ++i_) { const int t_ = 8 * w + i_; qraw[i_] = 0u; kraw[i_] = 0u; \
+            if (t_ < g.T) { const bf16* hr_ = H + (rb_ + t_) * LDH; qraw[i_] = *(const unsigned*)(hr_ + C_QG + g.hd * 128 + d0); kraw[i_] = *(const unsigned*)(hr_ + C_KG + g.hd * 128 + d0); } } } while (0)
+#define GLA_PUT_LR() do { if (tid < 128) { LAS float* d_ = (LAS float*)(lds + G_LR) + (tid >> 1) * 16 + (tid & 1) * 8; \
+        *(LAS f32x4*)d_ = (f32x4){bflo(lrp.x), bfhi(lrp.x), bflo(lrp.y), bfhi(lrp.y)}; *(LAS f32x4*)(d_ + 4) = (f32x4){bflo(lrp.z), bfhi(lrp.z), bflo(lrp.w), bfhi(lrp.w)}; } } while (0)
+    GLA_ISSUE(g.c_begin);
+    GLA_PUT_LR();
+    __syncthreads();
+    for (int c = g.c_begin; c < g.c_begin + g.nchunks; ++c) {
+        const size_t rowb = g.row0 + (size_t)c * 64; const int cid = g.cid0 + 4 * c;
+        u32x4 vraw[2][2];
+        if (need_state) GLA_ISSUE_V(c);
+        float cs0[8], cs1[8];
         float run0 = 0.f, run1 = 0.f;
-#pragma unroll
-        for (int i = 0; i < 8; ++i) { const int t = 8 * w + i; const bool tv = t < T;
-            float la0 = 0.f, la1 = 0.f; qraw[i] = 0u; kraw[i] = 0u;
-            if (tv) { const bf16* hr = H + (rowb + t) * LDH;
-                float lr[16]; { float a[8], bb[8]; load8_h(hr + C_LR, a); load8_h(hr + C_LR + 8, bb);
-#pragma unroll
-                    for (int e = 0; e < 8; ++e) { lr[e] = a[e]; lr[8 + e] = bb[e]; } }
-                float z0 = bg.x, z1 = bg.y;
-#pragma unroll
-                for (int r = 0; r < 16; ++r) { z0 += lr[r] * wg0[r]; z1 += lr[r] * wg1[r]; }
-                la0 = (fminf(z0, 0.f) - __logf(1.f + __expf(-fabsf(z0)))) * (1.f / 16.f);
-                la1 = (fminf(z1, 0.f) - __logf(1.f + __expf(-fabsf(z1)))) * (1.f / 16.f);
-                if (FULL) qraw[i] = *(const unsigned*)(hr + C_QG + hd * 128 + d0); kraw[i] = *(const unsigned*)(hr + C_KG + hd * 128 + d0); }
-            run0 += la0; run1 += la1; cs0[i] = run0; cs1[i] = run1; }
-        seg[w * 128 + d0] = run0; seg[w * 128 + d0 + 1] = run1;
-        u32x4 vraw[2][2];
-#pragma unroll
-        for (int it = 0; it < 2; ++it) { const int unit = tid + NTHREADS * it, tp = unit & 31, dvb = unit >> 5;
-#pragma unroll
-            for (int k = 0; k < 2; ++k) { const int t = 2 * tp + k; vraw[it][k] = (u32x4){0u, 0u, 0u, 0u};
-                if (t < T) vraw[it][k] = *(const u32x4*)(H + (rowb + t) * LDH + C_VG + hd * 256 + 8 * dvb); } }
-        __syncthreads();
+        { f32x2_t wgv[16];
+#pragma unroll
+          for (int r = 0; r < 16; ++r) wgv[r] = *(LAS const f32x2_t*)(lds + G_WG + r * 512 + d0 * 4);
+#pragma unroll
+          for (int i = 0; i < 8; ++i) { const int t = 8 * w + i;
+            LAS const f32x4* lp = (LAS const f32x4*)(lds + G_LR + t * 64);
+            f32x2_t z = bg;
+#pragma unroll
+            for (int r4 = 0; r4 < 4; ++r4) { const f32x4 l4 = lp[r4];
+                z += wgv[4 * r4] * (f32x2_t){l4.x, l4.x}; z += wgv[4 * r4 + 1] * (f32x2_t){l4.y, l4.y}; z += wgv[4 * r4 + 2] * (f32x2_t){l4.z, l4.z}; z += wgv[4 * r4 + 3] * (f32x2_t){l4.w, l4.w}; }
+            float la0 = (fminf(z.x, 0.f) - __logf(1.f + __expf(-fabsf(z.x)))) * (1.f / 16.f);
+            float la1 = (fminf(z.y, 0.f) - __logf(1.f + __expf(-fabsf(z.y)))) * (1.f / 16.f);
+            if (t >= g.T) { la0 = 0.f; la1 = 0.f; }
+            run0 += la0; run1 += la1; cs0[i] = run0; cs1[i] = run1; } }
+        *(LAS f32x2_t*)(seg + w * 128 + d0) = (f32x2_t){run0, run1};
+        BAR_LDS();
         float pre0 = 0.f, pre1 = 0.f, tot0 = 0.f, tot1 = 0.f;
 #pragma unroll
         for (int ww = 0; ww < 8; ++ww) { const f32x2_t sv = *(LAS const f32x2_t*)(seg + ww * 128 + d0); tot0 += sv.x; tot1 += sv.y; if (ww < w) { pre0 += sv.x; pre1 += sv.y; } }
-        if (w == 0) { dvec[d0] = __expf(tot0); dvec[d0 + 1] = __expf(tot1); }
+        const float et0 = __expf(tot0), et1 = __expf(tot1);
+        if (w == 0) *(LAS f32x2_t*)(dvec + d0) = (f32x2_t){et0, et1};
         gt0 += tot0; gt1 += tot1;
         unsigned ko0[4], ko1[4];
 #pragma unroll
         for (int i = 0; i < 8; ++i) { const int t = 8 * w + i;
             const float bc0 = pre0 + cs0[i], bc1 = pre1 + cs1[i];
             const float q0 = bflo(qraw[i]), q1 = bfhi(qraw[i]), k0 = bflo(kraw[i]), k1 = bfhi(kraw[i]);
-            const float e0 = __expf(bc0), e1 = __expf(bc1);
-            if (FULL) { *(LAS unsigned*)(lds + G_QD + t * GQ_STRIDE + dp * 4) = pk2(q0 * e0 * 0.08838834764831845f, q1 * e1 * 0.08838834764831845f);
-                *(LAS unsigned*)(lds + G_KD + t * GQ_STRIDE + dp * 4) = pk2(k0 * __expf(-bc0), k1 * __expf(-bc1)); }
-            const float o0 = k0 * __expf(tot0 - bc0), o1 = k1 * __expf(tot1 - bc1);
+            const float e0 = __expf(bc0), e1 = __expf(bc1), r0 = __builtin_amdgcn_rcpf(e0), r1 = __builtin_amdgcn_rcpf(e1);
+            *(LAS unsigned*)(lds + G_QD + t * GQ_STRIDE + dp * 4) = pk2(q0 * e0 * 0.08838834764831845f, q1 * e1 * 0.08838834764831845f);
+            *(LAS unsigned*)(lds + G_KD + t * GQ_STRIDE + dp * 4) = pk2(k0 * r0, k1 * r1);
+            const float o0 = k0 * (et0 * r0), o1 = k1 * (et1 * r1);
             if (i & 1) { ko0[i >> 1] = pk2(__uint_as_float(ko0[i >> 1]), o0); ko1[i >> 1] = pk2(__uint_as_float(ko1[i >> 1]), o1); }
             else { ko0[i >> 1] = __float_as_uint(o0); ko1[i >> 1] = __float_as_uint(o1); } }
         *(LAS u32x4*)(lds + G_KT + d0 * GT_STRIDE + w * 16) = (u32x4){ko0[0], ko0[1], ko0[2], ko0[3]};
         *(LAS u32x4*)(lds + G_KT + (d0 + 1) * GT_STRIDE + w * 16) = (u32x4){ko1[0], ko1[1], ko1[2], ko1[3]};
-#pragma unroll
-        for (int it = 0; it < 2; ++it) { const int unit = tid + NTHREADS * it, tp = unit & 31, dvb = unit >> 5;
-            const u32x4 a = vraw[it][0], bq = vraw[it][1];
-            LAS unsigned char* vb = lds + G_VT + (8 * dvb) * GT_STRIDE + tp * 4;
-            *(LAS unsigned*)(vb + 0 * GT_STRIDE) = (a.x & 0xffffu) | (bq.x << 16); *(LAS unsigned*)(vb + 1 * GT_STRIDE) = (a.x >> 16) | (bq.x & 0xffff0000u);
-            *(LAS unsigned*)(vb + 2 * GT_STRIDE) = (a.y & 0xffffu) | (bq.y << 16); *(LAS unsigned*)(vb + 3 * GT_STRIDE) = (a.y >> 16) | (bq.y & 0xffff0000u);
-            *(LAS unsigned*)(vb + 4 * GT_STRIDE) = (a.z & 0xffffu) | (bq.z << 16); *(LAS unsigned*)(vb + 5 * GT_STRIDE) = (a.z >> 16) | (bq.z & 0xffff0000u);
-            *(LAS unsigned*)(vb + 6 * GT_STRIDE) = (a.w & 0xffffu) | (bq.w << 16); *(LAS unsigned*)(vb + 7 * GT_STRIDE) = (a.w >> 16) | (bq.w & 0xffff0000u); }
-        __syncthreads();
-        if (FULL) {
+        if (need_state) gla_put_vt(lds, tid, vraw);
+        const bool more = c + 1 < g.c_begin + g.nchunks;
+        if (more) GLA_ISSUE(c + 1);
+        BAR_LDS();
+#pragma unroll
+        for (int i = 0; i < 2; ++i) { const int p = tid + NTHREADS * i, fr = p >> 4, pc = p & 15;
+            if (fr < g.T) { bf16* hr = H + (rowb + fr) * LDH + g.hd * 128 + pc * 8;
+                *(u32x4*)(hr + C_QG) = *(LAS const u32x4*)(lds + G_QD + fr * GQ_STRIDE + pc * 16);
+                *(u32x4*)(hr + C_KG) = *(LAS const u32x4*)(lds + G_KD + fr * GQ_STRIDE + pc * 16); }
+            const int dk = p >> 3, p8 = p & 7;
+            *(u32x4*)(KT + ((size_t)cid * 128 + dk) * 64 + p8 * 8) = *(LAS const u32x4*)(lds + G_KT + dk * GT_STRIDE + p8 * 16); }
+        if (tid < 32) *(f32x4*)(DVB + (size_t)cid * 128 + tid * 4) = *(LAS const f32x4*)(dvec + tid * 4);
+        if (need_state) gla_state_update(lds, S, w, r32, hh);
+        if (more) GLA_PUT_LR();
+        BAR_LDS();
+    }
+#undef GLA_ISSUE
+#undef GLA_PUT_LR
+    if (need_state) {
+        float* so = LBUF + ((size_t)item * 128) * 256 + 32 * w + r32;
+#pragma unroll
+        for (int mt = 0; mt < 4; ++mt)
+#pragma unroll
+            for (int e = 0; e < 16; ++e) so[(size_t)(32 * mt + 8 * (e >> 2) + 4 * hh + (e & 3)) * 256] = S[mt][e];
+        if (w == 0) *(f32x2_t*)(DBUF + (size_t)item * 128 + d0) = (f32x2_t){__expf(gt0), __expf(gt1)};
+    }
+}
+
+DI void gla_scan(const Params& P, LAS unsigned char* lds, int tid, int item) {
+    asm volatile("" : "+v"(tid));
+    const bf16* H = (const bf16*)(P.ws + WS_H); bf16* MIX = (bf16*)(P.ws + WS_MIX); const bf16* KT = (const bf16*)(P.ws + WS_KT); const float* DVB = (const float*)(P.ws + WS_DV);
+    const float* LBUF = (const float*)(P.ws + WS_L); const float* DBUF = (const float*)(P.ws + WS_D);
+    const int lane = tid & 63, w = tid >> 6, r32 = lane & 31, hh = lane >> 5;
+    const GlaItem g = gla_item(item);
+    if (tid < 64) *(LAS f32x4*)(lds + G_GN + tid * 16) = *(const f32x4*)(P.gng + tid * 4);
+    f32x16 S[4];
+#pragma unroll
+    for (int mt = 0; mt < 4; ++mt) S[mt] = zero16();
+    if (g.sample) { const float* sp = P.state + ((size_t)g.bh * 128) * 256 + 32 * w + r32;
+#pragma unroll
+        for (int mt = 0; mt < 4; ++mt)
+#pragma unroll
+            for (int e = 0; e < 16; ++e) S[mt][e] = sp[(size_t)(32 * mt + 8 * (e >> 2) + 4 * hh + (e & 3)) * 256]; }
+    else {
+        for (int gp = 0; gp < g.grp; ++gp) { const float* lp = LBUF + ((size_t)(g.bh * 8 + gp) * 128) * 256 + 32 * w + r32; const float* dpv = DBUF + (size_t)(g.bh * 8 + gp) * 128;
+#pragma unroll
+            for (int mt = 0; mt < 4; ++mt)
+#pragma unroll
+                for (int q4 = 0; q4 < 4; ++q4) { const f32x4 d4 = *(const f32x4*)(dpv + 32 * mt + 8 * q4 + 4 * hh);
+#pragma unroll
+                    for (int e = 0; e < 4; ++e) S[mt][4 * q4 + e] = S[mt][4 * q4 + e] * d4[e] + lp[(size_t)(32 * mt + 8 * q4 + 4 * hh + e) * 256]; } } }
+    u32x4 qdr[2], kdr[2], ktr[2], vraw[2][2]; f32x4 dvr = (f32x4){0.f, 0.f, 0.f, 0.f};
+#define SCAN_ISSUE(CH) do { const size_t rb_ = g.row0 + (size_t)(CH) * 64; const int cid_ = g.cid0 + 4 * (CH); \
+        _Pragma("unroll") for (int i_ = 0; i_ < 2; ++i_) { const int p_ = tid + NTHREADS * i_, fr_ = p_ >> 4, pc_ = p_ & 15; \
+            qdr[i_] = (u32x4){0u, 0u, 0u, 0u}; kdr[i_] = (u32x4){0u, 0u, 0u, 0u}; \
+            if (fr_ < g.T) { const bf16* hr_ = H + (rb_ + fr_) * LDH + g.hd * 128 + pc_ * 8; qdr[i_] = *(const u32x4*)(hr_ + C_QG); kdr[i_] = *(const u32x4*)(hr_ + C_KG); } \
+            ktr[i_] = *(const u32x4*)(KT + ((size_t)cid_ * 128 + (p_ >> 3)) * 64 + (p_ & 7) * 8); } \
+        if (tid < 32) dvr = *(const f32x4*)(DVB + (size_t)cid_ * 128 + tid * 4); \
+        GLA_ISSUE_V(CH); } while (0)
+    SCAN_ISSUE(g.c_begin);
+    for (int c = g.c_begin; c < g.c_begin + g.nchunks; ++c) {
+        const size_t rowb = g.row0 + (size_t)c * 64;
+#pragma unroll
+        for (int i = 0; i < 2; ++i) { const int p = tid + NTHREADS * i, fr = p >> 4, pc = p & 15;
+            *(LAS u32x4*)(lds + G_QD + fr * GQ_STRIDE + pc * 16) = qdr[i]; *(LAS u32x4*)(lds + G_KD + fr * GQ_STRIDE + pc * 16) = kdr[i];
+            *(LAS u32x4*)(lds + G_KT + (p >> 3) * GT_STRIDE + (p & 7) * 16) = ktr[i]; }
+        if (tid < 32) *(LAS f32x4*)(lds + G_DV + tid * 16) = dvr;
+        gla_put_vt(lds, tid, vraw);
+        const bool more = c + 1 < g.c_begin + g.nchunks;
+        if (more) SCAN_ISSUE(c + 1);
+        BAR_LDS();
         if (w < 3) { const int it = (w >= 1), jt = (w == 2);
             f32x16 a = zero16();
 #pragma unroll
@@ -518,34 +705,26 @@
         else if (w == 3) {
 #pragma unroll
             for (int q4 = 0; q4 < 4; ++q4) *(LAS u32x2*)(lds + G_ATT + r32 * GT_STRIDE + (32 + 8 * q4 + 4 * hh) * 2) = (u32x2){0u, 0u}; }
-        __syncthreads();
-        f32x16 oacc[2]; oacc[0] = zero16(); oacc[1] = zero16();
-#pragma unroll
-        for (int mt = 0; mt < 4; ++mt) {
+        BAR_LDS();
+#pragma unroll
+        for (int it = 0; it < 2; ++it) { f32x16 oacc = zero16();
+#pragma unroll
+          for (int mt = 0; mt < 4; ++mt) {
             const bf16x8 s0 = pack_step<0>(S[mt]), s1 = pack_step<1>(S[mt]);
-#pragma unroll
-            for (int it = 0; it < 2; ++it) { LAS const unsigned char* qb = lds + G_QD + (32 * it + r32) * GQ_STRIDE + (32 * mt + 4 * hh) * 2;
-                oacc[it] = MFMA32(s0, lds_2xb64(qb, qb + 16), oacc[it]);
-                oacc[it] = MFMA32(s1, lds_2xb64(qb + 32, qb + 48), oacc[it]); } }
-#pragma unroll
-        for (int s = 0; s < 4; ++s) { const bf16x8 va = lds_b128(lds + G_VT + (32 * w + r32) * GT_STRIDE + (16 * s + 8 * hh) * 2);
-#pragma unroll
-            for (int it = 0; it < 2; ++it) oacc[it] = MFMA32(va, lds_b128(lds + G_ATT + (32 * it + r32) * GT_STRIDE + (16 * s + 8 * hh) * 2), oacc[it]); }
-#pragma unroll
-        for (int it = 0; it < 2; ++it)
-#pragma unroll
-            for (int q4 = 0; q4 < 4; ++q4)
-                *(LAS u32x2*)(lds + G_OST + (32 * it + r32) * GO_STRIDE + (32 * w + 8 * q4 + 4 * hh) * 2) = (u32x2){pk2(oacc[it][4 * q4], oacc[it][4 * q4 + 1]), pk2(oacc[it][4 * q4 + 2], oacc[it][4 * q4 + 3])};
-        }
-#pragma unroll
-        for (int mt = 0; mt < 4; ++mt) {
-#pragma unroll
-            for (int q4 = 0; q4 < 4; ++q4) { const f32x4 dv4 = *(LAS const f32x4*)(dvec + 32 * mt + 8 * q4 + 4 * hh);
-                S[mt][4 * q4] *= dv4.x; S[mt][4 * q4 + 1] *= dv4.y; S[mt][4 * q4 + 2] *= dv4.z; S[mt][4 * q4 + 3] *= dv4.w; }
-#pragma unroll
-            for (int s = 0; s < 4; ++s) S[mt] = MFMA32(lds_b128(lds + G_KT + (32 * mt + r32) * GT_STRIDE + (16 * s + 8 * hh) * 2), lds_b128(lds + G_VT + (32 * w + r32) * GT_STRIDE + (16 * s + 8 * hh) * 2), S[mt]); }
-        __syncthreads();
-        if (FULL) {
+            LAS const unsigned char* qb = lds + G_QD + (32 * it + r32) * GQ_STRIDE + (32 * mt + 4 * hh) * 2;
+            oacc = MFMA32(s0, lds_2xb64(qb, qb + 16), oacc);
+            oacc = MFMA32(s1, lds_2xb64(qb + 32, qb + 48), oacc); }
+#pragma unroll
+          for (int s = 0; s < 4; ++s) oacc = MFMA32(lds_b128(lds + G_VT + (32 * w + r32) * GT_STRIDE + (16 * s + 8 * hh) * 2), lds_b128(lds + G_ATT + (32 * it + r32) * GT_STRIDE + (16 * s + 8 * hh) * 2), oacc);
+#pragma unroll
+          for (int q4 = 0; q4 < 4; ++q4)
+            *(LAS u32x2*)(lds + G_OST + (32 * it + r32) * GO_STRIDE + (32 * w + 8 * q4 + 4 * hh) * 2) = (u32x2){pk2(oacc[4 * q4], oacc[4 * q4 + 1]), pk2(oacc[4 * q4 + 2], oacc[4 * q4 + 3])}; }
+        gla_state_update(lds, S, w, r32, hh);
+        u32x4 ggraw[4];
+        { const int i = tid >> 3, part = tid & 7;
+#pragma unroll
+          for (int q = 0; q < 4; ++q) { ggraw[q] = (u32x4){0u, 0u, 0u, 0u}; if (i < g.T) ggraw[q] = *(const u32x4*)(H + (rowb + i) * LDH + C_GG + g.hd * 256 + (8 * q + part) * 8); } }
+        BAR_LDS();
         { const int i = tid >> 3, part = tid & 7; float ov[4][8]; float ss = 0.f;
 #pragma unroll
           for (int q = 0; q < 4; ++q) { const u32x4 rv = *(LAS const u32x4*)(lds + G_OST + i * GO_STRIDE + (8 * q + part) * 16);
@@ -554,25 +733,25 @@
               for (int e = 0; e < 8; ++e) ss += ov[q][e] * ov[q][e]; }
           ss += __shfl_xor(ss, 1); ss += __shfl_xor(ss, 2); ss += __shfl_xor(ss, 4);
           const float rs = rsqrtf(ss * (1.f / 256.f) + EPS);
-          if (i < T) { const size_t hrow = rowb + i;
-#pragma unroll
-              for (int q = 0; q < 4; ++q) { const int cq = 8 * q + part; float gv[8]; load8_h(H + hrow * LDH + C_GG + hd * 256 + cq * 8, gv);
-                  const f32x4 n0 = *(const f32x4*)(P.gng + cq * 8), n1 = *(const f32x4*)(P.gng + cq * 8 + 4);
-                  u32x4 o; o.x = pk2(ov[q][0] * rs * n0.x * silu(gv[0]), ov[q][1] * rs * n0.y * silu(gv[1])); o.y = pk2(ov[q][2] * rs * n0.z * silu(gv[2]), ov[q][3] * rs * n0.w * silu(gv[3]));
-                  o.z = pk2(ov[q][4] * rs * n1.x * silu(gv[4]), ov[q][5] * rs * n1.y * silu(gv[5])); o.w = pk2(ov[q][6] * rs * n1.z * silu(gv[6]), ov[q][7] * rs * n1.w * silu(gv[7]));
-                  *(u32x4*)(MIX + hrow * DM + 1024 + hd * 256 + cq * 8) = o; } } }
-            }
-    }
-    if (!FULL || sample || grp == 7) {
-        float* so = (!FULL ? LBUF + ((size_t)item * 128) * 256 : P.out + (sample ? O_GS : O_GP) + ((size_t)bh * 128) * 256) + 32 * w + r32;
+          if (i < g.T) { const size_t hrow = rowb + i;
+#pragma unroll
+              for (int q = 0; q < 4; ++q) { const int cq = 8 * q + part; const u32x4 gr = ggraw[q];
+                  const f32x4 n0 = *(LAS const f32x4*)(lds + G_GN + cq * 32), n1 = *(LAS const f32x4*)(lds + G_GN + cq * 32 + 16);
+                  u32x4 o; o.x = pk2(ov[q][0] * rs * n0.x * silu(bflo(gr.x)), ov[q][1] * rs * n0.y * silu(bfhi(gr.x))); o.y = pk2(ov[q][2] * rs * n0.z * silu(bflo(gr.y)), ov[q][3] * rs * n0.w * silu(bfhi(gr.y)));
+                  o.z = pk2(ov[q][4] * rs * n1.x * silu(bflo(gr.z)), ov[q][5] * rs * n1.y * silu(bfhi(gr.z))); o.w = pk2(ov[q][6] * rs * n1.z * silu(bflo(gr.w)), ov[q][7] * rs * n1.w * silu(bfhi(gr.w)));
+                  *(u32x4*)(MIX + hrow * DM + 1024 + g.hd * 256 + cq * 8) = o; } } }
+    }
+#undef SCAN_ISSUE
+    if (g.sample || g.grp == 7) {
+        float* so = P.out + (g.sample ? O_GS : O_GP) + ((size_t)g.bh * 128) * 256 + 32 * w + r32;
 #pragma unroll
         for (int mt = 0; mt < 4; ++mt)
 #pragma unroll
             for (int e = 0; e < 16; ++e) so[(size_t)(32 * mt + 8 * (e >> 2) + 4 * hh + (e & 3)) * 256] = S[mt][e];
-        if (!FULL && w == 0) { DBUF[(size_t)item * 128 + d0] = __expf(gt0); DBUF[(size_t)item * 128 + d0 + 1] = __expf(gt1); }
     }
     __syncthreads();
 }
+#undef GLA_ISSUE_V
 __global__ void __launch_bounds__(NTHREADS, 2) hymba_fwd(Params P) {
     extern __shared__ __attribute__((aligned(16))) unsigned char smem[];
     LAS unsigned char* lds = (LAS unsigned char*)smem;
@@ -588,21 +767,16 @@
       pg8::gemm_phase<pg8::EpiH, pg8::StaticOrder, true, true>(lds, g, S, E); }
     grid.sync();
 
+    win_items(P, tid);
 #pragma unroll 1
-    for (int ph = 0; ph < 2; ++ph) {
-        if (ph == 0) win_items(P, tid);
+    for (int it = blk; it < 320; it += G) { gla_prep(P, lds, tid, (it < 256) ? ((it & 31) * 8 + (it >> 5)) : it); __syncthreads(); }
+    grid.sync();
 #pragma unroll 1
-        for (int v = blk; v < 256; v += G) { const int grp = v >> 5, bh = v & 31;
-            const int nfull = (ph == 0) ? ((grp == 7) ? 2 : 0) : 1;
+    for (int it = blk; it < 320; it += G) gla_scan(P, lds, tid, (it < 256) ? ((it & 31) * 8 + (it >> 5)) : it);
+    att_loop(P, lds, tid, blk, G, 2048);
 #pragma unroll 1
-            for (int k = 0; k < nfull; ++k) gla_run<true>(P, lds, tid, ph == 0 ? 2 : 1, ph == 0 ? 2 * bh + k : bh * 8 + grp);
-            if (ph == 0 && grp < 7) gla_run<false>(P, lds, tid, 0, bh * 8 + grp); }
-        int ub, us, ue;
-        if (ph == 0) { const int A0 = (G >= 64) ? 32 : G, ib = blk - (G - A0); ub = (ib >= 0) ? ib : 96; us = A0; ue = 96; } else { ub = 96 + blk; us = G; ue = 2048 + 64; }
-#pragma unroll 1
-        for (int u = ub; u < ue; u += us) { att_unit(P, lds, tid, u); __syncthreads(); }
-        grid.sync();
-    }
+    for (int u = 2048 + blk; u < 2048 + 64; u += G) { att_unit(P, lds, tid, u); __syncthreads(); }
+    grid.sync();
 
     { pg8::Gemm g{MIX, WO, MT, DM, DM}; pg8::StaticOrder S; S.init(MT, DM, G, blk);
       pg8::EpiRes E{P.x_p, P.x_s, P.out, MP / 256};
```

Result: faster. 1.461 ms (-5.9%).
